# Performance work log

Hardware: AMD Instinct MI355X
Metric: run time of the kernel (lower is better)

Reference implementation:

```python
"""Hybrid parallel-branch diffusion backbone: DEPTH layers over latent tokens with a context prefix.

Inputs:
  x      (BATCH, SEQ, D_MODEL)      noisy latent tokens on a flattened grid (row = t // GRID_W, col = t % GRID_W)
  c      (BATCH, D_MODEL)           per-sample conditioning vector (timestep + pooled condition)
  ctx    (BATCH, CTX_LEN, D_MODEL)  context tokens (no grid, no position)
  c_ctx  (D_MODEL,)                 learned constant conditioning vector for context tokens
  per-layer parameters stacked along a leading DEPTH axis.
Output:
  (BATCH, SEQ, D_MODEL) latent stream after the final RMSNorm.

Each layer: adaLN-modulated RMSNorm -> one combined input projection whose columns feed four parallel
mixers (GQA attention with qk-RMSNorm and 2-D axial rotary, short gated conv, grouped 2-D Fourier
mixing, multi-scale centred pooling) plus four per-channel sigmoid branch gates -> per-branch
projections to D_MODEL -> gated sum -> one output projection -> adaLN gate + residual; then an
adaLN-modulated ConvFFN (gated MLP with centred depthwise width-3 conv) + residual. Context tokens go
through the same weights, modulated by c_ctx, and only read context; latent queries attend to latent
plus all context keys in one softmax.
"""
import jax, jax.numpy as jnp
from jax import lax

D_MODEL = 1024
BATCH = 8
SEQ = 2048
DEPTH = 2

CTX_LEN = 256
GRID_W = 64
NORM_EPS = 1e-6

N_HEADS = 8
N_KV_HEADS = 2
HEAD_DIM = 64
Q_GROUP = N_HEADS // N_KV_HEADS
Q_WIDTH = N_HEADS * HEAD_DIM
KV_WIDTH = N_KV_HEADS * HEAD_DIM
ROPE_THETA = 10000.0
AXIS_PAIRS = HEAD_DIM // 4
Q_BLOCK = 128

SC_WIDTH = 256
FOURIER_GROUPS = 4
FOURIER_WIDTH = 256
FOURIER_GROUP = FOURIER_WIDTH // FOURIER_GROUPS
POOL_WINDOWS = (2, 4, 8, 16)
POOL_WIDTH = 256
POOL_GROUP = POOL_WIDTH // len(POOL_WINDOWS)

N_BRANCHES = 4
D_FF = 2816

OFF_Q = 0
OFF_K = OFF_Q + Q_WIDTH
OFF_V = OFF_K + KV_WIDTH
OFF_SC = OFF_V + KV_WIDTH
OFF_F = OFF_SC + 3 * SC_WIDTH
OFF_P = OFF_F + FOURIER_WIDTH
OFF_G = OFF_P + POOL_WIDTH
IN_WIDTH = OFF_G + N_BRANCHES * D_MODEL


def rmsnorm(x, g):
    xf = x.astype(jnp.float32)
    y = xf * lax.rsqrt(jnp.mean(xf * xf, axis=-1, keepdims=True) + NORM_EPS)
    return (y * g.astype(jnp.float32)).astype(x.dtype)


def adaln(cvec, w_mod, b_mod):
    m = jax.nn.silu(cvec) @ w_mod + b_mod
    return m.reshape(cvec.shape[0], 6, D_MODEL)


def modulate(h, shift, scale):
    return h * (1.0 + scale[:, None, :]) + shift[:, None, :]


def dwconv3(x, w):
    xp = jnp.pad(x, ((0, 0), (1, 1), (0, 0)))
    return xp[:, :-2] * w[0] + xp[:, 1:-1] * w[1] + xp[:, 2:] * w[2]


def axial_rope(n):
    rows = n // GRID_W
    row = jnp.repeat(jnp.arange(rows), GRID_W).astype(jnp.float32)
    col = jnp.tile(jnp.arange(GRID_W), rows).astype(jnp.float32)
    inv = ROPE_THETA ** (-jnp.arange(AXIS_PAIRS, dtype=jnp.float32) / AXIS_PAIRS)
    ang = jnp.stack([row[:, None] * inv, col[:, None] * inv], axis=1)
    ang = ang[None, :, None, :, None, :]
    return jnp.cos(ang), jnp.sin(ang)


def apply_rope(x, cos, sin):
    b, n, h, _ = x.shape
    xr = x.astype(jnp.float32).reshape(b, n, h, 2, 2, AXIS_PAIRS)
    rot = jnp.concatenate([-xr[..., 1:2, :], xr[..., 0:1, :]], axis=-2)
    return (xr * cos + rot * sin).reshape(b, n, h, HEAD_DIM).astype(x.dtype)


def kv_heads(z_kv, k_gain):
    b, n, _ = z_kv.shape
    k = rmsnorm(z_kv[..., :KV_WIDTH].reshape(b, n, N_KV_HEADS, HEAD_DIM), k_gain)
    v = z_kv[..., KV_WIDTH:].reshape(b, n, N_KV_HEADS, HEAD_DIM)
    return k, v


def attend_blocked(q, k, v):
    b, n, _, _ = q.shape
    nb = n // Q_BLOCK
    qb = q.reshape(b, nb, Q_BLOCK, N_KV_HEADS, Q_GROUP, HEAD_DIM).transpose(1, 0, 2, 3, 4, 5)
    scale = HEAD_DIM ** -0.5

    def one_block(qq):
        s = jnp.einsum("bqkgd,bskd->bkgqs", qq, k).astype(jnp.float32) * scale
        p = jax.nn.softmax(s, axis=-1).astype(v.dtype)
        return jnp.einsum("bkgqs,bskd->bqkgd", p, v)

    o = lax.map(one_block, qb)
    return o.transpose(1, 0, 2, 3, 4, 5).reshape(b, n, Q_WIDTH)


def pool_minus_identity(x):
    _, n, _ = x.shape
    xf = x.astype(jnp.float32)
    cs = jnp.pad(jnp.cumsum(xf, axis=1), ((0, 0), (1, 0), (0, 0)))
    t = jnp.arange(n)
    outs = []
    for gi, w in enumerate(POOL_WINDOWS):
        left, right = (w - 1) // 2, w // 2
        lo = jnp.maximum(t - left, 0)
        hi = jnp.minimum(t + right + 1, n)
        sl = slice(gi * POOL_GROUP, (gi + 1) * POOL_GROUP)
        csg = cs[..., sl]
        cnt = (hi - lo).astype(jnp.float32)[None, :, None]
        mean = (jnp.take(csg, hi, axis=1) - jnp.take(csg, lo, axis=1)) / cnt
        outs.append(mean - xf[..., sl])
    return jnp.concatenate(outs, axis=-1).astype(x.dtype)


def token_mixers(z, k, v, q_gain, conv_sc, pool_mat, pool_scale,
                 w_br_attn, w_br_sc, w_br_f, w_br_p, w_out, rope, ctx_kv):
    b, n, _ = z.shape
    q = rmsnorm(z[..., OFF_Q:OFF_K].reshape(b, n, N_HEADS, HEAD_DIM), q_gain)
    if rope is not None:
        cos, sin = rope
        q = apply_rope(q, cos, sin)
        k = apply_rope(k, cos, sin)
    if ctx_kv is not None:
        k = jnp.concatenate([k, ctx_kv[0]], axis=1)
        v = jnp.concatenate([v, ctx_kv[1]], axis=1)
    o_attn = attend_blocked(q, k, v) @ w_br_attn
    zs = z[..., OFF_SC:OFF_F]
    gb, gc, xs = zs[..., :SC_WIDTH], zs[..., SC_WIDTH:2 * SC_WIDTH], zs[..., 2 * SC_WIDTH:]
    o_sc = (gb * dwconv3(gc * xs, conv_sc)) @ w_br_sc
    xg = z[..., OFF_F:OFF_P].astype(jnp.float32).reshape(b, n, FOURIER_GROUPS, FOURIER_GROUP)
    xfour = jnp.fft.fft2(xg, axes=(1, 3), norm="ortho").real.astype(z.dtype).reshape(b, n, FOURIER_WIDTH)
    o_f = xfour @ w_br_f
    pooled = pool_minus_identity(z[..., OFF_P:OFF_G]).reshape(b, n, len(POOL_WINDOWS), POOL_GROUP)
    yp = jnp.einsum("bngc,gcd->bngd", pooled, pool_mat).reshape(b, n, POOL_WIDTH) * pool_scale
    o_p = yp @ w_br_p
    g = jax.nn.sigmoid(z[..., OFF_G:].reshape(b, n, N_BRANCHES, D_MODEL))
    y = g[:, :, 0] * o_attn + g[:, :, 1] * o_sc + g[:, :, 2] * o_f + g[:, :, 3] * o_p
    return y @ w_out


def conv_ffn(h, w_up, conv_w, w_down):
    u = dwconv3(h @ w_up, conv_w)
    a, bval = u[..., :D_FF], u[..., D_FF:]
    return (jax.nn.silu(a) * bval) @ w_down


def setup_inputs(seed: int = 0) -> dict:
    key = jax.random.key(seed)
    ks = jax.random.split(key, 24)
    f32 = jnp.float32

    def nrm(k, shape, scale):
        return jax.random.normal(k, shape, f32) * scale

    L, D = DEPTH, D_MODEL
    return {
        "x": nrm(ks[0], (BATCH, SEQ, D), 1.0),
        "c": nrm(ks[1], (BATCH, D), 1.0),
        "ctx": nrm(ks[2], (BATCH, CTX_LEN, D), 1.0),
        "c_ctx": nrm(ks[3], (D,), 1.0),
        "w_mod": nrm(ks[4], (L, D, 6 * D), 0.5 * D ** -0.5),
        "b_mod": nrm(ks[5], (L, 6 * D), 0.02),
        "norm1": 1.0 + nrm(ks[6], (L, D), 0.02),
        "norm2": 1.0 + nrm(ks[7], (L, D), 0.02),
        "w_in": nrm(ks[8], (L, D, IN_WIDTH), D ** -0.5),
        "conv_sc": nrm(ks[9], (L, 3, SC_WIDTH), 3 ** -0.5),
        "qk_gain": 1.0 + nrm(ks[10], (L, 2, HEAD_DIM), 0.02),
        "pool_mat": nrm(ks[11], (L, len(POOL_WINDOWS), POOL_GROUP, POOL_GROUP), POOL_GROUP ** -0.5),
        "pool_scale": 1.0 + nrm(ks[12], (L, POOL_WIDTH), 0.02),
        "w_br_attn": nrm(ks[13], (L, Q_WIDTH, D), Q_WIDTH ** -0.5),
        "w_br_sc": nrm(ks[14], (L, SC_WIDTH, D), SC_WIDTH ** -0.5),
        "w_br_f": nrm(ks[15], (L, FOURIER_WIDTH, D), FOURIER_WIDTH ** -0.5),
        "w_br_p": nrm(ks[16], (L, POOL_WIDTH, D), POOL_WIDTH ** -0.5),
        "w_out": nrm(ks[17], (L, D, D), D ** -0.5),
        "w_up": nrm(ks[18], (L, D, 2 * D_FF), D ** -0.5),
        "w_conv_ffn": nrm(ks[19], (L, 3, 2 * D_FF), 3 ** -0.5),
        "w_down": nrm(ks[20], (L, D_FF, D), D_FF ** -0.5),
        "final_norm": 1.0 + nrm(ks[21], (D,), 0.02),
    }


def reference(x, c, ctx, c_ctx, w_mod, b_mod, norm1, norm2, w_in, conv_sc, qk_gain, pool_mat,
              pool_scale, w_br_attn, w_br_sc, w_br_f, w_br_p, w_out, w_up, w_conv_ffn, w_down, final_norm):
    rope = axial_rope(x.shape[1])
    lat, cx = x, ctx
    for l in range(DEPTH):
        m_lat = adaln(c, w_mod[l], b_mod[l])
        m_ctx = adaln(c_ctx[None], w_mod[l], b_mod[l])
        q_gain, k_gain = qk_gain[l, 0], qk_gain[l, 1]
        mixer_params = (q_gain, conv_sc[l], pool_mat[l], pool_scale[l],
                        w_br_attn[l], w_br_sc[l], w_br_f[l], w_br_p[l], w_out[l])
        last = l == DEPTH - 1

        hc = modulate(rmsnorm(cx, norm1[l]), m_ctx[:, 0], m_ctx[:, 1])
        if last:
            kc, vc = kv_heads(hc @ w_in[l][:, OFF_K:OFF_SC], k_gain)
        else:
            zc = hc @ w_in[l]
            kc, vc = kv_heads(zc[..., OFF_K:OFF_SC], k_gain)

        hl = modulate(rmsnorm(lat, norm1[l]), m_lat[:, 0], m_lat[:, 1])
        zl = hl @ w_in[l]
        kl, vl = kv_heads(zl[..., OFF_K:OFF_SC], k_gain)
        lat = lat + m_lat[:, 2][:, None, :] * token_mixers(zl, kl, vl, *mixer_params, rope, (kc, vc))
        hf = modulate(rmsnorm(lat, norm2[l]), m_lat[:, 3], m_lat[:, 4])
        lat = lat + m_lat[:, 5][:, None, :] * conv_ffn(hf, w_up[l], w_conv_ffn[l], w_down[l])

        if not last:
            cx = cx + m_ctx[:, 2][:, None, :] * token_mixers(zc, kc, vc, *mixer_params, None, None)
            hfc = modulate(rmsnorm(cx, norm2[l]), m_ctx[:, 3], m_ctx[:, 4])
            cx = cx + m_ctx[:, 5][:, None, :] * conv_ffn(hfc, w_up[l], w_conv_ffn[l], w_down[l])
    return rmsnorm(lat, final_norm)
```

## Files before the change

### kernel.hip

```cpp
#include <hip/hip_runtime.h>
#include <hip/hip_cooperative_groups.h>
#include <cstdio>
#include <cstdint>
namespace cg = cooperative_groups;

#define LAS __attribute__((address_space(3)))
#define DI __device__ __forceinline__
typedef unsigned short bf16_t;
typedef short bf16x8 __attribute__((ext_vector_type(8)));
typedef short s16x4 __attribute__((ext_vector_type(4)));
typedef float f32x4 __attribute__((ext_vector_type(4)));
typedef float f32x2_t __attribute__((ext_vector_type(2)));
typedef float f32x16 __attribute__((ext_vector_type(16)));
typedef unsigned u32x4 __attribute__((ext_vector_type(4)));
typedef unsigned u32x2 __attribute__((ext_vector_type(2)));
typedef __bf16 bf16x2_t __attribute__((ext_vector_type(2)));

constexpr int D = 1024, SEQ = 2048, NB = 8, CTXL = 256;
constexpr int ML = NB * SEQ;
constexpr int MC = NB * CTXL;
constexpr int MT = ML + MC;
constexpr int INW = 6144, DFF = 2816, UPW = 5632;
constexpr int NZ = 6400;
constexpr int SKV = SEQ + CTXL;
constexpr float EPS = 1e-6f;

constexpr size_t MiB = 1u << 20;
constexpr size_t WS_CTL = 0;
constexpr size_t WS_MODS = 64 * 1024;
constexpr size_t MODS_BYTES = 2 * 9 * 6144 * 4;
constexpr size_t WS_ROPE = 1 * MiB;
constexpr size_t WS_CX = 2 * MiB;
constexpr size_t WS_FML = 10 * MiB;
constexpr size_t WS_FMC = 26 * MiB;
constexpr size_t WS_WIN = 27 * MiB;
constexpr size_t WS_WBR = WS_WIN + (size_t)NZ * 1024 * 2;
constexpr size_t WS_WOUT = 42 * MiB;
constexpr size_t WS_H = 44 * MiB;
constexpr size_t WS_ACT4 = 44 * MiB;
constexpr size_t WS_ZQ = 89 * MiB;
constexpr size_t WS_ZS = 107 * MiB;
constexpr size_t WS_ZP = 134 * MiB;
constexpr size_t WS_KB = 143 * MiB;
constexpr size_t WS_VT = WS_KB + (size_t)NB * 2 * SKV * 64 * 2;
constexpr size_t WS_YTL = 152 * MiB;
constexpr size_t WS_YTC = 168 * MiB;
constexpr size_t WS_G8 = 170 * MiB;
constexpr size_t WS_PY = 134 * MiB;
constexpr size_t WS_Y = 89 * MiB;
constexpr size_t WS_ACT = 89 * MiB;
constexpr size_t WS_CXP = 190 * MiB;
constexpr size_t WS_WUP = 226 * MiB;
constexpr size_t WS_WDN = 237 * MiB;
constexpr size_t WS_RAW = 243 * MiB;
constexpr size_t WS_END = 256 * MiB;
static_assert(WS_WBR + 1024 * 1280 * 2 <= WS_WOUT && WS_VT + (size_t)NB * 2 * SKV * 64 * 2 <= WS_YTL, "ws map");
static_assert(WS_G8 + (size_t)MT * 4096 <= WS_WDN + 6 * MiB && WS_RAW + 288ull * 4 * UPW * 2 <= WS_END, "ws map");
static_assert(WS_ACT + (size_t)MT * DFF * 2 <= WS_WUP, "ws map");

constexpr int LDS_BYTES = 131072 + 4096;
#define REP_P2 1
#define REP_DFT 1
#define REP_ATTN 1
#define REP_SCP 1
#define REP_P4 1
#define REP_P7 1
#define REP_NORM 1

DI unsigned cvtpk(float lo, float hi) { f32x2_t v = {lo, hi}; bf16x2_t b = __builtin_convertvector(v, bf16x2_t); return __builtin_bit_cast(unsigned, b); }
DI float bflo(unsigned u) { return __uint_as_float(u << 16); }
DI float bfhi(unsigned u) { return __uint_as_float(u & 0xffff0000u); }
DI float wave_sum(float v) {
#pragma unroll
    for (int o = 1; o < 64; o <<= 1) v += __shfl_xor(v, o);
    return v;
}
DI int tid_() { int t; asm volatile("v_mov_b32 %0, %1" : "=v"(t) : "v"((int)threadIdx.x)); return t; }
DI float sigmoidf_(float v) { return 1.0f / (1.0f + __expf(-v)); }

struct Params { const float* in[22]; float* out; unsigned char* ws; };
typedef const __attribute__((address_space(4))) Params* KP;
DI KP getp() { KP q = (KP)__builtin_amdgcn_kernarg_segment_ptr(); asm volatile("" : "+s"(q)); return q; }

namespace pg8 {
constexpr int BM = 256, BK = 64, HALF = 128, HTB = HALF * BK * 2, STAGE_BYTES = 8 * HTB, NXCD = 8, WGM = 8;
DI int lds_byte(int r, int c) { const int st = (r >> 4) * 2 + (c >> 5), rr = r & 15, cc = c & 31, ob = rr * 64 + cc * 2; return st * 1024 + (ob ^ (((ob >> 9) & 1) << 5)); }
DI void stage_rc(int b, int& R, int& C) { const int st = b / 1024, sb = b % 1024, swz = sb ^ (((sb >> 9) & 1) << 5); R = (st >> 1) * 16 + swz / 64; C = (st & 1) * 32 + (swz % 64) / 2; }
DI int perm32(int rho) { const int n = rho >> 4, i = rho & 15; return 8 * (i >> 2) + 4 * n + (i & 3); }

struct Unit { int pm, pn, koff, nt, tag; };
struct Gemm { const bf16_t* A; const bf16_t* Bt; int lda, ldb; };

struct Sched {
    int nM, nN, nwg, G, c, nx, xpm0, xpn, sub, nt, xs;
    DI void init(int nM_, int nN_, int G_, int c_, int nt_) { nM = nM_; nN = nN_; nwg = nM * nN; G = G_; c = c_; nx = 0; xpm0 = 0; xpn = 0; sub = 1; nt = nt_; xs = 0; }
    DI bool next(int i, Unit& u) const {
        int ti = i, s = 0;
        if (sub == 4) { ti = i >> 2; s = i & 3; }
        const long L = (long)ti * G + c;
        if (L < nwg) {
            int wgid = (int)L; { const int q = nwg / NXCD, r = nwg % NXCD, xcd = wgid % NXCD, off = wgid / NXCD; wgid = (xcd < r ? xcd * (q + 1) : r * (q + 1) + (xcd - r) * q) + off; }
            const int nig = WGM * nN, gid = wgid / nig, fm = gid * WGM, gsz = (nM - fm) < WGM ? (nM - fm) : WGM;
            u.pm = fm + ((wgid % nig) % gsz); u.pn = (wgid % nig) / gsz;
        } else if (L - nwg < nx) {
            const int j = (int)(L - nwg);
            if (xs == 3) { const int t = j / 24; u.pm = 64 + t; u.pn = j - 24 * t; u.tag = 0; u.koff = 0; u.nt = nt; return true; }
            if (xs == 4) { u.pm = 64 + j; u.pn = 24; u.tag = 0; u.koff = 0; u.nt = nt; return true; }
            if (xs > 0) {
                const int tile = j >> 2, ks = j & 3; u.pm = 64 + (tile >> 2); u.pn = tile & 3; u.tag = 1 + ks;
                if (xs == 1) { u.koff = ks * 256; u.nt = 4; } else { u.koff = (ks == 0 ? 0 : ks == 1 ? 12 : ks == 2 ? 24 : 34) * 64; u.nt = ks < 2 ? 12 : 10; }
                return true;
            }
            u.pm = xpm0 + j; u.pn = xpn;
        }
        else return false;
        if (sub == 4) { u.tag = s; u.koff = (s == 0) ? 0 : 256 + 256 * s; u.nt = (s == 0) ? 8 : 4; }
        else { u.tag = 0; u.koff = 0; u.nt = nt; }
        return true;
    }
};

typedef f32x4 Acc[2][2][4][2];
DI void zero_acc(Acc& acc) {
#pragma unroll
    for (int a = 0; a < 2; ++a)
#pragma unroll
        for (int b = 0; b < 2; ++b)
#pragma unroll
            for (int m = 0; m < 4; ++m)
#pragma unroll
                for (int n = 0; n < 2; ++n) acc[a][b][m][n] = (f32x4){0.f, 0.f, 0.f, 0.f};
}

template <class Epi, bool ALIGN_EPI>
DI void gemm_phase(LAS unsigned char* lds, const Gemm g, const Sched& S, const Epi& E) {
    int tid; asm volatile("v_mov_b32 %0, %1" : "=v"(tid) : "v"((int)threadIdx.x));
    const int wid = __builtin_amdgcn_readfirstlane(tid >> 6), lane = tid & 63, wr = wid >> 2, wc = wid & 3, fr = lane & 15, fq = lane >> 4;
    unsigned voffA[2], voffB[2];
#pragma unroll
    for (int i = 0; i < 2; ++i) { int R, C; stage_rc(tid * 16 + i * 8192, R, C); const int Rb = Epi::PERM ? ((R & ~31) + perm32(R & 31)) : R;
        voffA[i] = (unsigned)(R * g.lda + C) * 2u; voffB[i] = (unsigned)(Rb * g.ldb + C) * 2u; }
    const size_t kstep = (size_t)(BK * 2);
    const size_t hstepA = (size_t)HALF * g.lda * 2, hstepB = (size_t)HALF * g.ldb * 2;
    const size_t tstepA = 2 * hstepA, tstepB = 2 * hstepB;
    const unsigned ldsw = (unsigned)wid * 1024u;
    const int aoff = lds_byte(wr * 64 + fr, fq * 8), boff = lds_byte(wc * 32 + fr, fq * 8);
#define PG8_SA(b, h) (((b) * 2 + (h)) * HTB)
#define PG8_SB(b, h) ((4 + (b) * 2 + (h)) * HTB)
#define PG8_STAGE(bufoff, gbase, voff) do { _Pragma("unroll") for (int _i = 0; _i < 2; ++_i) \
        __builtin_amdgcn_global_load_lds((const unsigned*)((const char*)(gbase) + (voff)[_i]), (LAS unsigned*)(lds + (bufoff) + ldsw + _i * 8192), 16, 0, 0); } while (0)
#define PG8_LDA(dst, b, h) do { _Pragma("unroll") for (int m = 0; m < 4; ++m) _Pragma("unroll") for (int k = 0; k < 2; ++k) dst[m][k] = *(const LAS bf16x8*)(lds + PG8_SA(b, h) + aoff + m * 2048 + k * 1024); } while (0)
#define PG8_LDB(dst, b, h) do { _Pragma("unroll") for (int n = 0; n < 2; ++n) _Pragma("unroll") for (int k = 0; k < 2; ++k) dst[n][k] = *(const LAS bf16x8*)(lds + PG8_SB(b, h) + boff + n * 2048 + k * 1024); } while (0)
#define PG8_MMA(ai, bj, At, Bt) do { __builtin_amdgcn_s_setprio(1); _Pragma("unroll") for (int m = 0; m < 4; ++m) _Pragma("unroll") for (int n = 0; n < 2; ++n) _Pragma("unroll") for (int k = 0; k < 2; ++k) \
        acc[ai][bj][m][n] = __builtin_amdgcn_mfma_f32_16x16x32_bf16(Bt[n][k], At[m][k], acc[ai][bj][m][n], 0, 0, 0); __builtin_amdgcn_s_setprio(0); } while (0)
#define PG8_WAIT_V(n) asm volatile("s_waitcnt vmcnt(" #n ")" ::: "memory")
#define PG8_WAIT_L(n) asm volatile("s_waitcnt lgkmcnt(" #n ")" ::: "memory")
#define PG8_BAR __builtin_amdgcn_s_barrier()
#define PG8_SCHED __builtin_amdgcn_sched_barrier(0)
    Unit cur, nxt; int ui = 0;
    if (!S.next(0, cur)) return;
    Acc acc;
    { int l2; asm volatile("v_mov_b32 %0, %1" : "=v"(l2) : "v"(lane)); E.init(acc, cur, wr, wc, l2 & 15, l2 >> 4); }
    PG8_WAIT_V(0);
    bf16x8 At[4][2], B0[2][2], B1[2][2];
    const char* cA = (const char*)g.A + (size_t)cur.pm * tstepA + (size_t)cur.koff * 2; const char* cB = (const char*)g.Bt + (size_t)cur.pn * tstepB + (size_t)cur.koff * 2;
    PG8_STAGE(PG8_SB(0, 0), cB, voffB); PG8_STAGE(PG8_SB(0, 1), cB + hstepB, voffB); PG8_STAGE(PG8_SA(0, 0), cA, voffA); PG8_STAGE(PG8_SA(0, 1), cA + hstepA, voffA);
    if (wr == 1) PG8_BAR;
    PG8_WAIT_V(2); PG8_BAR;
    PG8_STAGE(PG8_SB(1, 0), cB + kstep, voffB); PG8_STAGE(PG8_SA(1, 0), cA + kstep, voffA); PG8_STAGE(PG8_SB(1, 1), cB + hstepB + kstep, voffB);
    PG8_WAIT_V(6); PG8_BAR;
    for (;;) {
        const bool has_next = S.next(ui + 1, nxt);
        const char* nA = has_next ? (const char*)g.A + (size_t)nxt.pm * tstepA + (size_t)nxt.koff * 2 : cA;
        const char* nB = has_next ? (const char*)g.Bt + (size_t)nxt.pn * tstepB + (size_t)nxt.koff * 2 : cB;
        const int nt = cur.nt;
        for (int t = 0; t < nt; t += 2) {
            const bool last = (t == nt - 2);
            const char* a1 = cA + (size_t)(t + 1) * kstep;
            const char* a2 = last ? nA : cA + (size_t)(t + 2) * kstep; const char* b2 = last ? nB : cB + (size_t)(t + 2) * kstep;
            const char* a3 = a2 + kstep; const char* b3 = b2 + kstep;
            PG8_LDB(B0, 0, 0); PG8_LDB(B1, 0, 1); PG8_SCHED; PG8_LDA(At, 0, 0); PG8_STAGE(PG8_SA(1, 1), a1 + hstepA, voffA);
            PG8_WAIT_V(8); PG8_WAIT_L(0); PG8_BAR; PG8_MMA(0, 0, At, B0); PG8_MMA(0, 1, At, B1); PG8_BAR; PG8_SCHED;
            PG8_LDA(At, 0, 1); PG8_STAGE(PG8_SB(0, 0), b2, voffB); PG8_STAGE(PG8_SB(0, 1), b2 + hstepB, voffB); PG8_STAGE(PG8_SA(0, 0), a2, voffA);
            PG8_WAIT_V(8); PG8_WAIT_L(0); PG8_BAR; PG8_MMA(1, 0, At, B0); PG8_MMA(1, 1, At, B1); PG8_BAR; PG8_SCHED;
            PG8_LDB(B0, 1, 0); PG8_LDB(B1, 1, 1); PG8_SCHED; PG8_LDA(At, 1, 0); PG8_STAGE(PG8_SA(0, 1), a2 + hstepA, voffA);
            PG8_WAIT_V(8); PG8_WAIT_L(0); PG8_BAR; PG8_MMA(0, 0, At, B0); PG8_MMA(0, 1, At, B1); PG8_BAR; PG8_SCHED;
            PG8_LDA(At, 1, 1); PG8_STAGE(PG8_SB(1, 0), b3, voffB); PG8_STAGE(PG8_SB(1, 1), b3 + hstepB, voffB); PG8_STAGE(PG8_SA(1, 0), a3, voffA);
            PG8_WAIT_V(8); PG8_WAIT_L(0); PG8_BAR; PG8_MMA(1, 0, At, B0); PG8_MMA(1, 1, At, B1); PG8_BAR; PG8_SCHED;
        }
        if constexpr (ALIGN_EPI) { if (wr == 0) PG8_BAR; }
        int l2; asm volatile("v_mov_b32 %0, %1" : "=v"(l2) : "v"(lane));
        E(acc, cur, wr, wc, l2 & 15, l2 >> 4);
        if (!has_next) break;
        E.init(acc, nxt, wr, wc, l2 & 15, l2 >> 4);
        cur = nxt; cA = nA; cB = nB; ++ui;
        if constexpr (ALIGN_EPI) { if (wr == 1) PG8_BAR; }
    }
    PG8_WAIT_V(0);
    if constexpr (!ALIGN_EPI) { if (wr == 0) PG8_BAR; }
    PG8_BAR;
#undef PG8_SA
#undef PG8_SB
#undef PG8_STAGE
#undef PG8_LDA
#undef PG8_LDB
#undef PG8_MMA
#undef PG8_WAIT_V
#undef PG8_WAIT_L
#undef PG8_BAR
#undef PG8_SCHED
}
}
using pg8::Acc; using pg8::Unit;

struct EpiZ {
    static constexpr bool PERM = false;
    bf16_t *ZQ, *ZS, *ZP, *KB, *VT, *YTL, *YTC; unsigned char* G8;
    const float *ropec, *ropes, *qg, *kg;
    DI void init(Acc& acc, const Unit&, int, int, int, int) const { pg8::zero_acc(acc); }
    DI void operator()(Acc& acc, const Unit& u, int wr, int wc, int fr, int fq) const {
        const bool isctx = u.pm >= 64;
        const int pn = u.pn;
        if (pn <= 2) {
            if (pn == 2 && wc >= 2) {
                const int g = wc - 2;
#pragma unroll
                for (int ai = 0; ai < 2; ++ai)
#pragma unroll
                    for (int m = 0; m < 4; ++m) {
                        const int r = u.pm * 256 + ai * 128 + wr * 64 + m * 16 + fr;
                        int b, pos; if (!isctx) { b = r >> 11; pos = r & 2047; } else { const int rc = r - ML; b = rc >> 8; pos = SEQ + (rc & 255); }
                        bf16_t* vb = VT + ((size_t)(b * 2 + g) * 64) * SKV + pos;
#pragma unroll
                        for (int bj = 0; bj < 2; ++bj)
#pragma unroll
                            for (int n = 0; n < 2; ++n) {
                                const f32x4 v = acc[ai][bj][m][n];
                                const unsigned p0 = cvtpk(v[0], v[1]), p1 = cvtpk(v[2], v[3]);
                                const int e = 32 * bj + 16 * n + 4 * fq;
                                vb[(size_t)(e + 0) * SKV] = (bf16_t)(p0 & 0xffff); vb[(size_t)(e + 1) * SKV] = (bf16_t)(p0 >> 16);
                                vb[(size_t)(e + 2) * SKV] = (bf16_t)(p1 & 0xffff); vb[(size_t)(e + 3) * SKV] = (bf16_t)(p1 >> 16);
                            }
                    }
                return;
            }
            const bool isq = pn < 2;
            const float* gain = isq ? qg : kg;
            const float osc = isq ? (0.125f * 1.4426950408889634f) : 1.0f;
#pragma unroll
            for (int ai = 0; ai < 2; ++ai)
#pragma unroll
                for (int m = 0; m < 4; ++m) {
                    const int r = u.pm * 256 + ai * 128 + wr * 64 + m * 16 + fr;
                    float ss = 0.f;
#pragma unroll
                    for (int bj = 0; bj < 2; ++bj)
#pragma unroll
                        for (int n = 0; n < 2; ++n) { const f32x4 v = acc[ai][bj][m][n]; ss += (v[0] * v[0] + v[1] * v[1]) + (v[2] * v[2] + v[3] * v[3]); }
                    ss += __shfl_xor(ss, 16); ss += __shfl_xor(ss, 32);
                    const float rinv = rsqrtf(ss * (1.0f / 64.0f) + EPS) * osc;
                    int b, pos, t = 0; if (!isctx) { b = r >> 11; pos = r & 2047; t = pos; } else { const int rc = r - ML; b = rc >> 8; pos = SEQ + (rc & 255); }
                    bf16_t* dst;
                    if (isq) dst = ZQ + (size_t)r * 512 + (pn * 4 + wc) * 64;
                    else dst = KB + ((size_t)(b * 2 + wc) * SKV + pos) * 64;
#pragma unroll
                    for (int bj = 0; bj < 2; ++bj) {
                        const f32x4 g0 = *(const f32x4*)(gain + 32 * bj + 4 * fq), g1 = *(const f32x4*)(gain + 32 * bj + 16 + 4 * fq);
                        f32x4 x0 = acc[ai][bj][m][0] * rinv * g0, x1 = acc[ai][bj][m][1] * rinv * g1;
                        if (!isctx) {
                            const f32x4 cs = *(const f32x4*)(ropec + (t * 2 + bj) * 16 + 4 * fq), sn = *(const f32x4*)(ropes + (t * 2 + bj) * 16 + 4 * fq);
                            const f32x4 o0 = x0 * cs - x1 * sn, o1 = x1 * cs + x0 * sn; x0 = o0; x1 = o1;
                        }
                        u32x2 w0, w1; w0.x = cvtpk(x0[0], x0[1]); w0.y = cvtpk(x0[2], x0[3]); w1.x = cvtpk(x1[0], x1[1]); w1.y = cvtpk(x1[2], x1[3]);
                        *(u32x2*)(dst + 32 * bj + 4 * fq) = w0; *(u32x2*)(dst + 32 * bj + 16 + 4 * fq) = w1;
                    }
                }
            return;
        }
#pragma unroll
        for (int ai = 0; ai < 2; ++ai)
#pragma unroll
            for (int m = 0; m < 4; ++m) {
                const int r = u.pm * 256 + ai * 128 + wr * 64 + m * 16 + fr;
                int b, t; if (!isctx) { b = r >> 11; t = r & 2047; } else { const int rc = r - ML; b = rc >> 8; t = rc & 255; }
#pragma unroll
                for (int bj = 0; bj < 2; ++bj)
#pragma unroll
                    for (int n = 0; n < 2; ++n) {
                        const f32x4 v = acc[ai][bj][m][n];
                        const int c = 128 * bj + 32 * wc + 16 * n + 4 * fq;
                        if (pn >= 9) {
                            unsigned w = 0;
#pragma unroll
                            for (int x = 0; x < 4; ++x) { const float s = sigmoidf_(v[x]); int q = (int)(s * 256.0f); q = q > 255 ? 255 : (q < 0 ? 0 : q); w |= (unsigned)q << (8 * x); }
                            *(unsigned*)(G8 + (size_t)r * 4096 + (pn - 9) * 256 + c) = w;
                        } else if (pn <= 5) {
                            u32x2 w; w.x = cvtpk(v[0], v[1]); w.y = cvtpk(v[2], v[3]);
                            *(u32x2*)(ZS + (size_t)r * 768 + (pn - 3) * 256 + c) = w;
                        } else if (pn == 8) {
                            u32x2 w; w.x = cvtpk(v[0], v[1]); w.y = cvtpk(v[2], v[3]);
                            *(u32x2*)(ZP + (size_t)r * 256 + c) = w;
                        } else {
                            const int cs = pn - 6;
                            const unsigned p0 = cvtpk(v[0], v[1]), p1 = cvtpk(v[2], v[3]);
                            bf16_t* y; size_t st;
                            if (!isctx) { y = YTL + ((size_t)(b * 256 + c) * 4096) + cs * 2048 + t; st = 4096; }
                            else { y = YTC + ((size_t)(b * 256 + c) * 512) + cs * 256 + t; st = 512; }
                            y[0] = (bf16_t)(p0 & 0xffff); y[st] = (bf16_t)(p0 >> 16); y[2 * st] = (bf16_t)(p1 & 0xffff); y[3 * st] = (bf16_t)(p1 >> 16);
                        }
                    }
            }
    }
};

struct EpiDft {
    static constexpr bool PERM = true;
    bf16_t* ACT4; int rowbase, nrows;
    DI void init(Acc& acc, const Unit&, int, int, int, int) const { pg8::zero_acc(acc); }
    DI void operator()(Acc& acc, const Unit& u, int wr, int wc, int fr, int fq) const {
#pragma unroll
        for (int ai = 0; ai < 2; ++ai)
#pragma unroll
            for (int m = 0; m < 4; ++m) {
                const int r = rowbase + u.pn * nrows + u.pm * 256 + ai * 128 + wr * 64 + m * 16 + fr;
#pragma unroll
                for (int bj = 0; bj < 2; ++bj) {
                    const f32x4 v0 = acc[ai][bj][m][0], v1 = acc[ai][bj][m][1];
                    u32x4 w; w.x = cvtpk(v0[0], v0[1]); w.y = cvtpk(v0[2], v0[3]); w.z = cvtpk(v1[0], v1[1]); w.w = cvtpk(v1[2], v1[3]);
                    *(u32x4*)(ACT4 + (size_t)r * 1280 + 768 + 128 * bj + 32 * wc + 8 * fq) = w;
                }
            }
    }
};

struct EpiBr {
    static constexpr bool PERM = true;
    const unsigned char* G8; bf16_t* Y; unsigned char* PY;
    DI void init(Acc& acc, const Unit&, int, int, int, int) const { pg8::zero_acc(acc); }
    DI void operator()(Acc& acc, const Unit& u, int wr, int wc, int fr, int fq) const {
        const unsigned char* ub = G8 + ((size_t)u.pm * 256 + wr * 64) * 4096 + u.tag * 1024 + u.pn * 256 + 32 * wc;
        const unsigned lo = (unsigned)(fr * 4096 + 8 * fq);
        unsigned char* pyb = PY + (size_t)((wr * 4 + wc) * 64 + fr + 16 * fq) * 16;
        bf16_t* yb = Y + ((size_t)u.pm * 256 + wr * 64) * 1024 + u.pn * 256 + 32 * wc;
        const unsigned yo = (unsigned)(fr * 1024 + 8 * fq);
#pragma unroll
        for (int ai = 0; ai < 2; ++ai) {
            u32x2 gw[4][2];
#pragma unroll
            for (int m = 0; m < 4; ++m)
#pragma unroll
                for (int bj = 0; bj < 2; ++bj) gw[m][bj] = *(const u32x2*)(ub + ((ai * 128 + m * 16) * 4096 + bj * 128) + lo);
#pragma unroll
            for (int m = 0; m < 4; ++m)
#pragma unroll
                for (int bj = 0; bj < 2; ++bj) {
                    f32x4 v[2];
#pragma unroll
                    for (int n = 0; n < 2; ++n) { const unsigned w = n ? gw[m][bj].y : gw[m][bj].x;
#pragma unroll
                        for (int x = 0; x < 4; ++x) { const float gq = ((float)((w >> (8 * x)) & 255u) + 0.5f) * (1.0f / 256.0f); v[n][x] = acc[ai][bj][m][n][x] * gq; } }
                    unsigned char* pp = pyb + (size_t)(((ai * 4 + m) * 2 + bj) * 512) * 16;
                    if (u.tag != 0) {
                        const u32x4 pv = *(const u32x4*)pp;
                        v[0][0] += bflo(pv.x); v[0][1] += bfhi(pv.x); v[0][2] += bflo(pv.y); v[0][3] += bfhi(pv.y);
                        v[1][0] += bflo(pv.z); v[1][1] += bfhi(pv.z); v[1][2] += bflo(pv.w); v[1][3] += bfhi(pv.w);
                    }
                    u32x4 w; w.x = cvtpk(v[0][0], v[0][1]); w.y = cvtpk(v[0][2], v[0][3]); w.z = cvtpk(v[1][0], v[1][1]); w.w = cvtpk(v[1][2], v[1][3]);
                    if (u.tag != 3) *(u32x4*)pp = w;
                    else *(u32x4*)(yb + ((ai * 128 + m * 16) * 1024 + bj * 128) + yo) = w;
                }
        }
    }
};

struct EpiRes {
    static constexpr bool PERM = false;
    const float* srcL; float* dstL; const float* srcC; float* dstC; const float* gates; float* cxp;
    DI void init(Acc& acc, const Unit&, int, int, int, int) const { pg8::zero_acc(acc); }
    DI void operator()(Acc& acc, const Unit& u, int wr, int wc, int fr, int fq) const {
        const bool isctx = u.pm >= 64;
        const size_t rb = isctx ? ((size_t)(u.pm - 64) * 256 + wr * 64) : ((size_t)u.pm * 256 + wr * 64);
        const float* sb = (isctx ? srcC : srcL) + rb * D + u.pn * 256 + 32 * wc;
        float* db = (isctx ? dstC : dstL) + rb * D + u.pn * 256 + 32 * wc;
        const float* gb = gates + (size_t)(isctx ? 8 : (u.pm >> 3)) * 6144 + u.pn * 256 + 32 * wc;
        const unsigned lo = (unsigned)(fr * D + 4 * fq), go = (unsigned)(4 * fq);
        if (u.tag >= 2) {
            float* pb = cxp + (size_t)(u.tag - 2) * MC * D + rb * D + u.pn * 256 + 32 * wc;
#pragma unroll
            for (int ai = 0; ai < 2; ++ai)
#pragma unroll
                for (int m = 0; m < 4; ++m)
#pragma unroll
                    for (int bj = 0; bj < 2; ++bj)
#pragma unroll
                        for (int n = 0; n < 2; ++n) {
                            const int co = (ai * 128 + m * 16) * D + bj * 128 + n * 16;
                            const f32x4 gg = *(const f32x4*)(gb + (bj * 128 + n * 16) + go);
                            *(f32x4*)(pb + co + lo) = gg * acc[ai][bj][m][n];
                        }
            return;
        }
#pragma unroll
        for (int ai = 0; ai < 2; ++ai)
#pragma unroll
            for (int m = 0; m < 4; ++m) {
#pragma unroll
                for (int bj = 0; bj < 2; ++bj)
#pragma unroll
                    for (int n = 0; n < 2; ++n) {
                        const int co = (ai * 128 + m * 16) * D + bj * 128 + n * 16;
                        const f32x4 s = *(const f32x4*)(sb + co + lo), gg = *(const f32x4*)(gb + (bj * 128 + n * 16) + go);
                        *(f32x4*)(db + co + lo) = s + gg * acc[ai][bj][m][n];
                    }
                if (m == 3) asm volatile("" ::: "memory");
            }
    }
};

struct EpiUp {
    static constexpr bool PERM = true;
    bf16_t* ACT; bf16_t* RAW; const float* wconv;
    DI void init(Acc& acc, const Unit&, int, int, int, int) const { pg8::zero_acc(acc); }
    DI void operator()(Acc& acc, const Unit& u, int wr, int wc, int fr, int fq) const {
        const int lane = fr + 16 * fq;
        const int jl = 32 * wc + 8 * fq;
        const int ja = u.pn * 128 + jl;
        bf16_t* ab = ACT + ((size_t)u.pm * 256 + wr * 64) * DFF + u.pn * 128 + 32 * wc;
        const unsigned alo = (unsigned)(fr * DFF + 8 * fq);
#pragma unroll
        for (int ai = 0; ai < 2; ++ai) {
            const int rbase = u.pm * 256 + ai * 128 + wr * 64;
#pragma unroll
            for (int m = 0; m < 4; m += 3) {
                const bool dump = (m == 0) ? (fr < 2) : (fr >= 14);
                if (dump) {
                    const int slot = (m == 0) ? (2 + fr) : (fr - 14);
                    bf16_t* rw = RAW + ((size_t)(rbase >> 6) * 4 + slot) * UPW;
#pragma unroll
                    for (int bj = 0; bj < 2; ++bj) {
                        const f32x4 v0 = acc[ai][bj][m][0], v1 = acc[ai][bj][m][1];
                        u32x4 w; w.x = cvtpk(v0[0], v0[1]); w.y = cvtpk(v0[2], v0[3]); w.z = cvtpk(v1[0], v1[1]); w.w = cvtpk(v1[2], v1[3]);
                        *(u32x4*)(rw + bj * DFF + ja) = w;
                    }
                }
            }
#pragma unroll
            for (int n = 0; n < 2; ++n) {
#pragma unroll
                for (int xp = 0; xp < 2; ++xp) {
                    float act[4][2];
#pragma unroll
                    for (int xx = 0; xx < 2; ++xx) {
                        const int x = 2 * xp + xx;
                        float ca[4], cb[4];
#pragma unroll
                        for (int bj = 0; bj < 2; ++bj) {
                            const float* wp = wconv + bj * DFF + ja + 4 * n + x;
                            const float w0 = wp[0], w1 = wp[UPW], w2 = wp[2 * UPW];
                            float R[4], L[4];
#pragma unroll
                            for (int m = 0; m < 4; ++m) { const int vi = __float_as_int(acc[ai][bj][m][n][x]);
                                R[m] = __int_as_float(__builtin_amdgcn_update_dpp(vi, vi, 0x121, 0xF, 0xF, false));
                                L[m] = __int_as_float(__builtin_amdgcn_update_dpp(vi, vi, 0x12F, 0xF, 0xF, false)); }
#pragma unroll
                            for (int m = 0; m < 4; ++m) {
                                const float up = (fr > 0) ? R[m] : (m > 0 ? R[m > 0 ? m - 1 : 0] : 0.f);
                                const float dn = (fr < 15) ? L[m] : (m < 3 ? L[m < 3 ? m + 1 : 3] : 0.f);
                                const float cv = w0 * up + w1 * acc[ai][bj][m][n][x] + w2 * dn;
                                if (bj == 0) ca[m] = cv; else cb[m] = cv;
                            }
                        }
#pragma unroll
                        for (int m = 0; m < 4; ++m) act[m][xx] = ca[m] * sigmoidf_(ca[m]) * cb[m];
                    }
#pragma unroll
                    for (int m = 0; m < 4; ++m) {
                        const bool skip = (m == 0 && fr == 0) || (m == 3 && fr == 15);
                        if (!skip) *(unsigned*)(ab + ((ai * 128 + m * 16) * DFF + 4 * n + 2 * xp) + alo) = cvtpk(act[m][0], act[m][1]);
                    }
                    asm volatile("" ::: "memory");
                }
            }
        }
    }
};

DI void transpose_item(const float* W, int ldn, int k0, int n0, bf16_t* WT, int drow0, int ldd, int koff, LAS float* scr, int lane) {
#pragma unroll 8
    for (int i = 0; i < 32; ++i) { const int kk = 2 * i + (lane >> 5); scr[kk * 33 + (lane & 31)] = W[(size_t)(k0 + kk) * ldn + n0 + (lane & 31)]; }
    asm volatile("s_waitcnt lgkmcnt(0)" ::: "memory");
    const int c = lane & 7;
#pragma unroll
    for (int j = 0; j < 4; ++j) { const int n = (lane >> 3) + 8 * j; const LAS float* s = scr + (8 * c) * 33 + n;
        u32x4 o; o.x = cvtpk(s[0 * 33], s[1 * 33]); o.y = cvtpk(s[2 * 33], s[3 * 33]); o.z = cvtpk(s[4 * 33], s[5 * 33]); o.w = cvtpk(s[6 * 33], s[7 * 33]);
        *(u32x4*)(WT + (size_t)(drow0 + n) * ldd + koff + k0 + 8 * c) = o; }
    asm volatile("s_waitcnt lgkmcnt(0)" ::: "memory");
}
DI int win_dest(int n0) {
    if (n0 < 768) { const int tile = n0 >> 8, within = n0 & 255, hd = within >> 6, e = within & 63; return tile * 256 + 128 * (e >> 5) + 32 * hd + (e & 31); }
    if (n0 < 1536) return n0;
    if (n0 < 1792) return -1;
    return n0 + 256;
}
DI int wup_dest(int n0) { if (n0 < DFF) return 256 * (n0 >> 7) + (n0 & 127); const int j = n0 - DFF; return 256 * (j >> 7) + 128 + (j & 127); }

DI void conv_mixer(int l, LAS unsigned char* lds, int G) {
    KP q = getp(); unsigned char* ws = q->ws;
    const int tid = tid_(), lane = tid & 63, wave = tid >> 6;
    const int gw = blockIdx.x * 8 + wave, NGW = G * 8;
    LAS float* scr = (LAS float*)(lds + wave * 8448);
    bf16_t* WinT = (bf16_t*)(ws + WS_WIN); bf16_t* WbrT = (bf16_t*)(ws + WS_WBR); bf16_t* WoutT = (bf16_t*)(ws + WS_WOUT);
    const float* w_in = q->in[8] + (size_t)l * D * INW;
    constexpr int I_IN = 16 * 192, I_BA = 8 * 32, I_BS = 4 * 32, I_O = 16 * 32;
    constexpr int NIT = I_IN + I_BA + 2 * I_BS + I_O;
    for (int it = gw; it < NIT; it += NGW) {
        int r = it;
        if (r < I_IN) { const int kb = r / 192, nb = r % 192, n0 = nb * 32, d = win_dest(n0); if (d >= 0) transpose_item(w_in, INW, kb * 64, n0, WinT, d, 1024, 0, scr, lane); continue; } r -= I_IN;
        if (r < I_BA) { const int kb = r / 32, nb = r % 32; transpose_item(q->in[13] + (size_t)l * 512 * D, D, kb * 64, nb * 32, WbrT, nb * 32, 1280, 0, scr, lane); continue; } r -= I_BA;
        if (r < I_BS) { const int kb = r / 32, nb = r % 32; transpose_item(q->in[14] + (size_t)l * 256 * D, D, kb * 64, nb * 32, WbrT, nb * 32, 1280, 512, scr, lane); continue; } r -= I_BS;
        if (r < I_BS) { const int kb = r / 32, nb = r % 32; transpose_item(q->in[15] + (size_t)l * 256 * D, D, kb * 64, nb * 32, WbrT, nb * 32, 1280, 768, scr, lane); continue; } r -= I_BS;
        { const int kb = r / 32, nb = r % 32; transpose_item(q->in[17] + (size_t)l * D * D, D, kb * 64, nb * 32, WoutT, nb * 32, 1024, 0, scr, lane); }
    }
    __syncthreads();
    LAS float* tab = (LAS float*)(lds + 8 * 8448);
    if (tid < 64) { float s, c; sincospif((float)tid * (1.0f / 32.0f), &s, &c); tab[tid] = c; tab[64 + tid] = s; }
    __syncthreads();
    const int gt = blockIdx.x * 512 + tid, NGT = G * 512;
    for (int e = gt; e < 512 * 1024; e += NGT) {
        const int k = e & 1023, nrow = e >> 10, cs = nrow >> 8, g = (nrow >> 6) & 3, k2 = nrow & 63;
        const float* src = w_in + (size_t)k * INW + 1536 + g * 64;
        const LAS float* tb = tab + cs * 64;
        float a = 0.f;
#pragma unroll 4
        for (int c4 = 0; c4 < 16; ++c4) { const f32x4 v = *(const f32x4*)(src + 4 * c4);
#pragma unroll
            for (int x = 0; x < 4; ++x) a += v[x] * tb[(k2 * (4 * c4 + x)) & 63]; }
        WinT[(size_t)(1536 + nrow) * 1024 + k] = (bf16_t)(cvtpk(a * 0.125f, 0.f) & 0xffff);
    }
    const float* pm = q->in[11] + (size_t)l * 4 * 64 * 64; const float* psc = q->in[12] + (size_t)l * 256; const float* wp = q->in[16] + (size_t)l * 256 * D;
    for (int e = gt; e < 256 * 1024; e += NGT) {
        const int n = e & 1023, gc = e >> 10, g = gc >> 6;
        float a = 0.f;
#pragma unroll 8
        for (int d = 0; d < 64; ++d) a += pm[(size_t)gc * 64 + d] * psc[g * 64 + d] * wp[(size_t)(g * 64 + d) * D + n];
        WbrT[(size_t)n * 1280 + 1024 + gc] = (bf16_t)(cvtpk(a, 0.f) & 0xffff);
    }
    __syncthreads();
}

DI void conv_ffn(int l, LAS unsigned char* lds, int G) {
    KP q = getp(); unsigned char* ws = q->ws;
    const int tid = tid_(), lane = tid & 63, wave = tid >> 6;
    const int gw = blockIdx.x * 8 + wave, NGW = G * 8;
    LAS float* scr = (LAS float*)(lds + wave * 8448);
    bf16_t* WupT = (bf16_t*)(ws + WS_WUP); bf16_t* WdnT = (bf16_t*)(ws + WS_WDN);
    constexpr int I_U = 16 * 176, I_D = 44 * 32;
    for (int it = gw; it < I_U + I_D; it += NGW) {
        int r = it;
        if (r < I_U) { const int kb = r / 176, nb = r % 176, n0 = nb * 32; transpose_item(q->in[18] + (size_t)l * D * UPW, UPW, kb * 64, n0, WupT, wup_dest(n0), 1024, 0, scr, lane); continue; } r -= I_U;
        { const int kb = r / 32, nb = r % 32; transpose_item(q->in[20] + (size_t)l * DFF * D, D, kb * 64, nb * 32, WdnT, nb * 32, DFF, 0, scr, lane); }
    }
}

DI void norm_rows2(const float* x0, const float* x1, const float* gain, const float* md0, const float* md1, int si, bf16_t* o0, bf16_t* o1, int lane, const float* part, float* wb) {
    const f32x4* xr0 = (const f32x4*)x0 + lane; const f32x4* xr1 = (const f32x4*)x1 + lane;
    f32x4 v0[4], v1[4]; float s0 = 0.f, s1 = 0.f;
#pragma unroll
    for (int j = 0; j < 4; ++j) { v0[j] = xr0[64 * j]; v1[j] = xr1[64 * j]; }
    if (part) {
#pragma unroll
        for (int pi = 0; pi < 3; ++pi) { const f32x4* p0 = (const f32x4*)(part + (size_t)pi * MC * D) + lane;
#pragma unroll
            for (int j = 0; j < 4; ++j) { v0[j] += p0[64 * j]; v1[j] += p0[256 + 64 * j]; } }
        f32x4* w0 = (f32x4*)wb + lane;
#pragma unroll
        for (int j = 0; j < 4; ++j) { w0[64 * j] = v0[j]; w0[256 + 64 * j] = v1[j]; }
    }
#pragma unroll
    for (int j = 0; j < 4; ++j) { s0 += (v0[j][0] * v0[j][0] + v0[j][1] * v0[j][1]) + (v0[j][2] * v0[j][2] + v0[j][3] * v0[j][3]); s1 += (v1[j][0] * v1[j][0] + v1[j][1] * v1[j][1]) + (v1[j][2] * v1[j][2] + v1[j][3] * v1[j][3]); }
    const float r0 = rsqrtf(wave_sum(s0) * (1.0f / D) + EPS), r1 = rsqrtf(wave_sum(s1) * (1.0f / D) + EPS);
#pragma unroll
    for (int j = 0; j < 4; ++j) {
        const int c = 256 * j + 4 * lane;
        const f32x4 g = *(const f32x4*)(gain + c);
        const f32x4 sh0 = *(const f32x4*)(md0 + si * 1024 + c), sc0 = *(const f32x4*)(md0 + (si + 1) * 1024 + c);
        const f32x4 sh1 = *(const f32x4*)(md1 + si * 1024 + c), sc1 = *(const f32x4*)(md1 + (si + 1) * 1024 + c);
        const f32x4 h0 = ((v0[j] * r0) * g) * (1.0f + sc0) + sh0, h1 = ((v1[j] * r1) * g) * (1.0f + sc1) + sh1;
        u32x2 w0; w0.x = cvtpk(h0[0], h0[1]); w0.y = cvtpk(h0[2], h0[3]);
        u32x2 w1; w1.x = cvtpk(h1[0], h1[1]); w1.y = cvtpk(h1[2], h1[3]);
        *(u32x2*)(o0 + c) = w0; *(u32x2*)(o1 + c) = w1;
    }
}
DI void norm_phase(const float* srcL, const float* srcC, bool do_ctx, const float* gain, const float* mods, int si, bf16_t* H, int G, const float* cxp, float* cxw) {
    const int tid = tid_(), lane = tid & 63, wave = tid >> 6;
    const int gw = blockIdx.x * 8 + wave, NGW = G * 8;
    const int nrows = do_ctx ? MT : ML;
    for (int r = 2 * gw; r < nrows; r += 2 * NGW) {
        const float *x0, *x1, *md0, *md1;
        if (r < ML) { x0 = srcL + (size_t)r * D; md0 = mods + (size_t)(r >> 11) * 6144; x1 = x0 + D; md1 = md0; }
        else { x0 = srcC + (size_t)(r - ML) * D; md0 = mods + (size_t)8 * 6144; x1 = x0 + D; md1 = md0; }
        const bool pc = (r >= ML) && cxp;
        norm_rows2(x0, x1, gain, md0, md1, si, H + (size_t)r * D, H + (size_t)(r + 1) * D, lane, pc ? cxp + (size_t)(r - ML) * D : nullptr, pc ? cxw + (size_t)(r - ML) * D : nullptr);
    }
}

DI void attn_qk(f32x16& p0, f32x16& p1, const LAS unsigned char* kl, const bf16x8 (&qf)[4], int r32, int h) {
    constexpr int PITCH = 144;
#pragma unroll
    for (int i = 0; i < 16; ++i) { p0[i] = 0.f; p1[i] = 0.f; }
#pragma unroll
    for (int s = 0; s < 4; ++s) {
        const bf16x8 ka = *(const LAS bf16x8*)(kl + r32 * PITCH + (16 * s + 8 * h) * 2);
        const bf16x8 kb2 = *(const LAS bf16x8*)(kl + (32 + r32) * PITCH + (16 * s + 8 * h) * 2);
        p0 = __builtin_amdgcn_mfma_f32_32x32x16_bf16(ka, qf[s], p0, 0, 0, 0);
        p1 = __builtin_amdgcn_mfma_f32_32x32x16_bf16(kb2, qf[s], p1, 0, 0, 0);
    }
}
#define ATTN_ITER(FAST, t, PC0, PC1, PN0, PN1, KW, VW, KL, VL) do { \
        const int cur = (t) & 1; \
        if ((t) + 3 < nkt) KL = *(const u32x4*)(kbase + ((size_t)((t) + 3) * 64 + srow) * 64 + sch * 8); \
        if ((t) + 2 < nkt) VL = *(const u32x4*)(vbase + (size_t)srow * SKV + ((t) + 2) * 64 + sch * 8); \
        if ((t) + 1 < nkt) attn_qk(PN0, PN1, lds + (cur ^ 1) * TB, qf, r32, h); \
        if (FAST) {                                           \
            f32x2_t rs = {0.f, 0.f}; \
            _Pragma("unroll") for (int i = 0; i < 16; i += 2) { \
                f32x2_t a0, a1; \
                a0.x = __builtin_amdgcn_exp2f(PC0[i]); a0.y = __builtin_amdgcn_exp2f(PC0[i + 1]); a1.x = __builtin_amdgcn_exp2f(PC1[i]); a1.y = __builtin_amdgcn_exp2f(PC1[i + 1]); \
                PC0[i] = a0.x; PC0[i + 1] = a0.y; PC1[i] = a1.x; PC1[i + 1] = a1.y; rs += a0 + a1; } \
            l_run += rs.x + rs.y; \
        } else { \
        float mx0 = fmaxf(PC0[0], PC1[0]), mx1 = fmaxf(PC0[1], PC1[1]); \
        _Pragma("unroll") for (int i = 2; i < 16; i += 2) { mx0 = fmaxf(mx0, fmaxf(PC0[i], PC1[i])); mx1 = fmaxf(mx1, fmaxf(PC0[i + 1], PC1[i + 1])); } \
        float mx = fmaxf(mx0, mx1); \
        mx = fmaxf(mx, __shfl_xor(mx, 32)); \
        const float m_new = fmaxf(m_run, mx); \
        const float alpha = __builtin_amdgcn_exp2f(m_run - m_new); \
        m_run = m_new; \
        const f32x2_t mm = {m_new, m_new}; \
        f32x2_t rs = {0.f, 0.f}; \
        _Pragma("unroll") for (int i = 0; i < 16; i += 2) { \
            f32x2_t a0 = (f32x2_t){PC0[i], PC0[i + 1]} - mm, a1 = (f32x2_t){PC1[i], PC1[i + 1]} - mm; \
            a0.x = __builtin_amdgcn_exp2f(a0.x); a0.y = __builtin_amdgcn_exp2f(a0.y); a1.x = __builtin_amdgcn_exp2f(a1.x); a1.y = __builtin_amdgcn_exp2f(a1.y); \
            PC0[i] = a0.x; PC0[i + 1] = a0.y; PC1[i] = a1.x; PC1[i + 1] = a1.y; rs += a0 + a1; } \
        l_run = l_run * alpha + (rs.x + rs.y); \
        _Pragma("unroll") for (int i = 0; i < 16; ++i) { o0[i] *= alpha; o1[i] *= alpha; } \
        } \
        const LAS unsigned char* vl = lds + 2 * TB + cur * TB; \
        _Pragma("unroll") for (int kb = 0; kb < 2; ++kb) \
        _Pragma("unroll") for (int s2 = 0; s2 < 2; ++s2) { \
                u32x4 pw; \
                if (kb == 0) { pw.x = cvtpk(PC0[8 * s2 + 0], PC0[8 * s2 + 1]); pw.y = cvtpk(PC0[8 * s2 + 2], PC0[8 * s2 + 3]); pw.z = cvtpk(PC0[8 * s2 + 4], PC0[8 * s2 + 5]); pw.w = cvtpk(PC0[8 * s2 + 6], PC0[8 * s2 + 7]); } \
                else { pw.x = cvtpk(PC1[8 * s2 + 0], PC1[8 * s2 + 1]); pw.y = cvtpk(PC1[8 * s2 + 2], PC1[8 * s2 + 3]); pw.z = cvtpk(PC1[8 * s2 + 4], PC1[8 * s2 + 5]); pw.w = cvtpk(PC1[8 * s2 + 6], PC1[8 * s2 + 7]); } \
                const bf16x8 pb = __builtin_bit_cast(bf16x8, pw); \
                const int kk = 32 * kb + 16 * s2 + 4 * h; \
                { const u32x2 lo = *(const LAS u32x2*)(vl + r32 * PITCH + kk * 2), hi = *(const LAS u32x2*)(vl + r32 * PITCH + (kk + 8) * 2); \
                  u32x4 vw; vw.x = lo.x; vw.y = lo.y; vw.z = hi.x; vw.w = hi.y; \
                  o0 = __builtin_amdgcn_mfma_f32_32x32x16_bf16(__builtin_bit_cast(bf16x8, vw), pb, o0, 0, 0, 0); } \
                { const u32x2 lo = *(const LAS u32x2*)(vl + (32 + r32) * PITCH + kk * 2), hi = *(const LAS u32x2*)(vl + (32 + r32) * PITCH + (kk + 8) * 2); \
                  u32x4 vw; vw.x = lo.x; vw.y = lo.y; vw.z = hi.x; vw.w = hi.y; \
                  o1 = __builtin_amdgcn_mfma_f32_32x32x16_bf16(__builtin_bit_cast(bf16x8, vw), pb, o1, 0, 0, 0); } \
            } \
        if ((t) + 2 < nkt) *(LAS u32x4*)(lds + cur * TB + soff) = KW;                   \
        if ((t) + 1 < nkt) *(LAS u32x4*)(lds + 2 * TB + (cur ^ 1) * TB + soff) = VW;    \
        __syncthreads(); \
    } while (0)

DI void attn_unit(LAS unsigned char* lds, const bf16_t* ZQ, const bf16_t* KB, const bf16_t* VT, bf16_t* ACT4, int b, int g, int qrow0, int key0, int nkt, bool fast) {
    const int tid = tid_(), wave = tid >> 6, lane = tid & 63, r32 = lane & 31, h = lane >> 5;
    const int head = g * 4 + (wave >> 1);
    const int qrow = qrow0 + (wave & 1) * 32 + r32;
    constexpr int PITCH = 144, TB = 64 * PITCH;
    bf16x8 qf[4];
#pragma unroll
    for (int s = 0; s < 4; ++s) qf[s] = *(const bf16x8*)(ZQ + (size_t)qrow * 512 + head * 64 + 16 * s + 8 * h);
    f32x16 o0, o1;
#pragma unroll
    for (int i = 0; i < 16; ++i) { o0[i] = 0.f; o1[i] = 0.f; }
    float m_run = -1e30f, l_run = 0.f;
    const bf16_t* kbase = KB + ((size_t)(b * 2 + g) * SKV + key0) * 64;
    const bf16_t* vbase = VT + ((size_t)(b * 2 + g) * 64) * SKV + key0;
    const int srow = tid >> 3, sch = tid & 7;
    const unsigned soff = (unsigned)(srow * PITCH + sch * 16);
    u32x4 kA = *(const u32x4*)(kbase + (size_t)srow * 64 + sch * 8);
    u32x4 vA = *(const u32x4*)(vbase + (size_t)srow * SKV + sch * 8);
    u32x4 kB = *(const u32x4*)(kbase + ((size_t)64 + srow) * 64 + sch * 8);
    u32x4 vB;
    __syncthreads();
    *(LAS u32x4*)(lds + soff) = kA;
    *(LAS u32x4*)(lds + 2 * TB + soff) = vA;
    *(LAS u32x4*)(lds + TB + soff) = kB;
    if (nkt > 2) kA = *(const u32x4*)(kbase + ((size_t)128 + srow) * 64 + sch * 8);
    vA = *(const u32x4*)(vbase + (size_t)srow * SKV + 64 + sch * 8);
    vB = vA; kB = kA;
    __syncthreads();
    f32x16 pa0, pa1, pb0, pb1;
    attn_qk(pa0, pa1, lds, qf, r32, h);
#pragma unroll
    for (int i = 0; i < 16; ++i) { pb0[i] = 0.f; pb1[i] = 0.f; }
    if (fast) {
#pragma nounroll
        for (int t = 0; t < nkt; t += 2) {
            ATTN_ITER(true, t, pa0, pa1, pb0, pb1, kA, vA, kB, vB);
            ATTN_ITER(true, t + 1, pb0, pb1, pa0, pa1, kB, vB, kA, vA);
        }
    } else {
#pragma nounroll
        for (int t = 0; t < nkt; t += 2) {
            ATTN_ITER(false, t, pa0, pa1, pb0, pb1, kA, vA, kB, vB);
            ATTN_ITER(false, t + 1, pb0, pb1, pa0, pa1, kB, vB, kA, vA);
        }
    }
    const float lt = l_run + __shfl_xor(l_run, 32);
    const float inv = 1.0f / lt;
    bf16_t* orow = ACT4 + (size_t)qrow * 1280 + head * 64;
#pragma unroll
    for (int g4 = 0; g4 < 4; ++g4) {
        u32x2 w; w.x = cvtpk(o0[4 * g4] * inv, o0[4 * g4 + 1] * inv); w.y = cvtpk(o0[4 * g4 + 2] * inv, o0[4 * g4 + 3] * inv);
        *(u32x2*)(orow + 8 * g4 + 4 * h) = w;
        u32x2 w2; w2.x = cvtpk(o1[4 * g4] * inv, o1[4 * g4 + 1] * inv); w2.y = cvtpk(o1[4 * g4 + 2] * inv, o1[4 * g4 + 3] * inv);
        *(u32x2*)(orow + 32 + 8 * g4 + 4 * h) = w2;
    }
}

DI void scpool_phase(const bf16_t* ZS, const bf16_t* ZP, bf16_t* ACT4, const float* convw, int nrows, int G) {
    const int tid = tid_(), lane = tid & 63, wave = tid >> 6;
    int gw = blockIdx.x * 8 + wave, NGW = G * 8;
    for (int r = gw; r < nrows; r += NGW) {
        int t, N; if (r < ML) { t = r & 2047; N = SEQ; } else { t = (r - ML) & 255; N = CTXL; }
        if (lane < 32) {
            const int c = lane * 8;
            float a[8];
#pragma unroll
            for (int j = 0; j < 8; ++j) a[j] = 0.f;
#pragma unroll
            for (int dt = -1; dt <= 1; ++dt) {
                if (t + dt >= 0 && t + dt < N) {
                    const bf16_t* row = ZS + (size_t)(r + dt) * 768;
                    const u32x4 gc = *(const u32x4*)(row + 256 + c), xs = *(const u32x4*)(row + 512 + c);
                    const f32x4 w0 = *(const f32x4*)(convw + (dt + 1) * 256 + c), w1 = *(const f32x4*)(convw + (dt + 1) * 256 + c + 4);
                    a[0] += w0[0] * bflo(gc.x) * bflo(xs.x); a[1] += w0[1] * bfhi(gc.x) * bfhi(xs.x);
                    a[2] += w0[2] * bflo(gc.y) * bflo(xs.y); a[3] += w0[3] * bfhi(gc.y) * bfhi(xs.y);
                    a[4] += w1[0] * bflo(gc.z) * bflo(xs.z); a[5] += w1[1] * bfhi(gc.z) * bfhi(xs.z);
                    a[6] += w1[2] * bflo(gc.w) * bflo(xs.w); a[7] += w1[3] * bfhi(gc.w) * bfhi(xs.w);
                }
            }
            const u32x4 gb = *(const u32x4*)(ZS + (size_t)r * 768 + c);
            u32x4 w; w.x = cvtpk(bflo(gb.x) * a[0], bfhi(gb.x) * a[1]); w.y = cvtpk(bflo(gb.y) * a[2], bfhi(gb.y) * a[3]);
            w.z = cvtpk(bflo(gb.z) * a[4], bfhi(gb.z) * a[5]); w.w = cvtpk(bflo(gb.w) * a[6], bfhi(gb.w) * a[7]);
            *(u32x4*)(ACT4 + (size_t)r * 1280 + 512 + c) = w;
        } else {
            const int c = (lane - 32) * 8, gi = c >> 6, wdw = 2 << gi, left = (wdw - 1) >> 1, right = wdw >> 1;
            const int lo = (t - left) > 0 ? (t - left) : 0, hi = (t + right + 1) < N ? (t + right + 1) : N;
            float a[8];
#pragma unroll
            for (int j = 0; j < 8; ++j) a[j] = 0.f;
            u32x4 pv[16];
#pragma unroll
            for (int i = 0; i < 16; ++i) { int tt = lo + i; tt = tt < hi ? tt : (hi - 1); pv[i] = *(const u32x4*)(ZP + (size_t)(r - t + tt) * 256 + c); }
#pragma unroll
            for (int i = 0; i < 16; ++i) if (lo + i < hi) {
                const u32x4 v = pv[i];
                a[0] += bflo(v.x); a[1] += bfhi(v.x); a[2] += bflo(v.y); a[3] += bfhi(v.y); a[4] += bflo(v.z); a[5] += bfhi(v.z); a[6] += bflo(v.w); a[7] += bfhi(v.w);
            }
            const float ic = 1.0f / (float)(hi - lo);
            const u32x4 x = *(const u32x4*)(ZP + (size_t)r * 256 + c);
            u32x4 w; w.x = cvtpk(a[0] * ic - bflo(x.x), a[1] * ic - bfhi(x.x)); w.y = cvtpk(a[2] * ic - bflo(x.y), a[3] * ic - bfhi(x.y));
            w.z = cvtpk(a[4] * ic - bflo(x.z), a[5] * ic - bfhi(x.z)); w.w = cvtpk(a[6] * ic - bflo(x.w), a[7] * ic - bfhi(x.w));
            *(u32x4*)(ACT4 + (size_t)r * 1280 + 1024 + c) = w;
        }
    }
}

DI void fixup_phase(const bf16_t* RAW, bf16_t* ACT, const float* wconv, int nchunks, int G) {
    const int tid = tid_();
    for (int it = blockIdx.x; it < nchunks * 2; it += G) {
        const int ch = it >> 1, which = it & 1;
        const int r = ch * 64 + (which ? 63 : 0);
        int t, N; if (r < ML) { t = r & 2047; N = SEQ; } else { t = (r - ML) & 255; N = CTXL; }
        const bf16_t *up, *mid, *dn;
        if (!which) { up = (t > 0) ? RAW + ((size_t)(ch - 1) * 4 + 1) * UPW : nullptr; mid = RAW + ((size_t)ch * 4 + 2) * UPW; dn = RAW + ((size_t)ch * 4 + 3) * UPW; }
        else { up = RAW + ((size_t)ch * 4 + 0) * UPW; mid = RAW + ((size_t)ch * 4 + 1) * UPW; dn = (t < N - 1) ? RAW + ((size_t)(ch + 1) * 4 + 2) * UPW : nullptr; }
        for (int j = tid; j < DFF; j += 512) {
            const float ua = up ? bflo(up[j]) : 0.f, ub = up ? bflo(up[DFF + j]) : 0.f;
            const float ma = bflo(mid[j]), mb = bflo(mid[DFF + j]);
            const float da = dn ? bflo(dn[j]) : 0.f, db = dn ? bflo(dn[DFF + j]) : 0.f;
            const float ca = wconv[j] * ua + wconv[UPW + j] * ma + wconv[2 * UPW + j] * da;
            const float cb = wconv[DFF + j] * ub + wconv[UPW + DFF + j] * mb + wconv[2 * UPW + DFF + j] * db;
            ACT[(size_t)r * DFF + j] = (bf16_t)(cvtpk(ca * sigmoidf_(ca) * cb, 0.f) & 0xffff);
        }
    }
}

#define XB_TMO      128
#define XB_XCNT(j)  (256  + 64 * (j))
#define XB_XSUB(j)  (1280 + 64 * (j))
#define XB_XGEN(j)  (2304 + 64 * (j))
#define XB_TOP      3328
#define XB_TOPGEN   3392
#define XCD_BAR_WORDS 3456
#define XB_SPIN_CAP (1u << 22)
DI unsigned xb_ld(unsigned* p)              { return __hip_atomic_load(p, __ATOMIC_RELAXED, __HIP_MEMORY_SCOPE_AGENT); }
DI unsigned xb_add(unsigned* p, unsigned v) { return __hip_atomic_fetch_add(p, v, __ATOMIC_RELAXED, __HIP_MEMORY_SCOPE_AGENT); }
DI unsigned xb_xcc_id() { return (unsigned)__builtin_amdgcn_s_getreg((3 << 11) | 20) & 0xFu; }
#define XB_SPIN(cond, bar) do { unsigned _sp = 0; while (cond) { __builtin_amdgcn_s_sleep(1); \
    if ((++_sp & 255u) == 0u) { if (xb_ld(&(bar)[XB_TMO])) break; if (_sp > XB_SPIN_CAP) { atomicAdd(&(bar)[XB_TMO], 1u); break; } } } } while (0)
DI void xcd_barrier_complete(unsigned* bar, unsigned x, unsigned& nloc, unsigned& nx) {
    const unsigned G = gridDim.x * gridDim.y * gridDim.z;
    unsigned sum, cnt, mine, sp = 0u;
    for (;;) {
        sum = 0u; cnt = 0u; mine = 0u;
#pragma unroll
        for (unsigned j = 0; j < 16; ++j) { const unsigned c = xb_ld(&bar[XB_XCNT(j)]); sum += c; cnt += (c > 0u) ? 1u : 0u; mine = (j == x) ? c : mine; }
        if (sum == G) break;
        __builtin_amdgcn_s_sleep(1);
        if ((++sp & 255u) == 0u) { if (xb_ld(&bar[XB_TMO])) break; if (sp > XB_SPIN_CAP) { atomicAdd(&bar[XB_TMO], 1u); break; } }
    }
    nloc = mine > 0u ? mine : 1u; nx = cnt > 0u ? cnt : 1u;
}
DI void xb_post(unsigned* bar) { if (threadIdx.x == 0) (void)xb_add(&bar[XB_XCNT(xb_xcc_id())], 1u); }
DI void xcd_barrier(unsigned* bar, volatile LAS unsigned* st) {
    asm volatile("s_waitcnt vmcnt(0)" ::: "memory");
    __syncthreads();
    if (threadIdx.x == 0) {
        const unsigned x = xb_xcc_id();
        __builtin_amdgcn_s_waitcnt(0);
        unsigned nloc = st[0], nx = st[1];
        if (nloc == 0u) { xcd_barrier_complete(bar, x, nloc, nx); st[0] = nloc; st[1] = nx; }
        const unsigned old = xb_add(&bar[XB_XSUB(x)], 1u);
        const unsigned gen = old / nloc;
        if (old + 1u == (gen + 1u) * nloc) {
            __builtin_amdgcn_fence(__ATOMIC_RELEASE, "agent");
            asm volatile("s_waitcnt vmcnt(0)" ::: "memory");
            const unsigned og = xb_add(&bar[XB_TOP], 1u);
            const unsigned tg = og / nx;
            if (og + 1u == (tg + 1u) * nx) xb_add(&bar[XB_TOPGEN], 1u);
            else XB_SPIN(xb_ld(&bar[XB_TOPGEN]) == tg, bar);
            __builtin_amdgcn_fence(__ATOMIC_ACQUIRE, "agent");
            xb_add(&bar[XB_XGEN(x)], 1u);
            asm volatile("s_waitcnt vmcnt(0)" ::: "memory");
        } else {
            XB_SPIN(xb_ld(&bar[XB_XGEN(x)]) == gen, bar);
            __builtin_amdgcn_fence(__ATOMIC_ACQUIRE, "agent");
            asm volatile("s_waitcnt vmcnt(0)" ::: "memory");
        }
    }
    __syncthreads();
}

DI void ph0(LAS unsigned char* lds) {
    KP q = getp(); unsigned char* ws = q->ws;
    const int tid = tid_(), G = gridDim.x, cu = blockIdx.x, gt = cu * 512 + tid, NGT = G * 512;
    float* MODS = (float*)(ws + WS_MODS);
    float* ROPEC = (float*)(ws + WS_ROPE); float* ROPES = ROPEC + 2048 * 32;
    bf16_t* FML = (bf16_t*)(ws + WS_FML); bf16_t* FMC = (bf16_t*)(ws + WS_FMC);
    LAS float* sm = (LAS float*)lds;
    const float* cvec = q->in[1]; const float* cctx = q->in[3]; const float* w_mod = q->in[4]; const float* b_mod = q->in[5];
    for (int it = cu; it < 192; it += G) {
        const int l = it / 96, rem = it % 96, kc = rem / 12, cb = rem % 12;
        __syncthreads();
        for (int e = tid; e < 9 * 128; e += 512) { const int v = e >> 7, k = kc * 128 + (e & 127); const float cv = (v < 8) ? cvec[v * D + k] : cctx[k]; sm[e] = cv / (1.0f + __expf(-cv)); }
        __syncthreads();
        const int j = cb * 512 + tid;
        float a[9];
#pragma unroll
        for (int v = 0; v < 9; ++v) a[v] = 0.f;
        const float* wp = w_mod + ((size_t)l * D + kc * 128) * INW + j;
#pragma unroll 4
        for (int k = 0; k < 128; ++k) { const float w = wp[(size_t)k * INW];
#pragma unroll
            for (int v = 0; v < 9; ++v) a[v] += sm[v * 128 + k] * w; }
        const float bm = (kc == 0) ? b_mod[l * INW + j] : 0.f;
#pragma unroll
        for (int v = 0; v < 9; ++v) atomicAdd(&MODS[(size_t)(l * 9 + v) * INW + j], a[v] + bm);
    }
    for (int e = gt; e < 2048 * 32; e += NGT) {
        const int t = e >> 5, ax = (e >> 4) & 1, i = e & 15;
        const float pos = (float)(ax ? (t & 63) : (t >> 6));
        const float inv = powf(10000.0f, -(float)i * (1.0f / 16.0f));
        float sn, cs; sincosf(pos * inv, &sn, &cs);
        ROPEC[e] = cs; ROPES[e] = sn;
    }
    for (int e = gt; e < 2048 * 512; e += NGT) {
        const int k1 = e >> 9, c8 = e & 511, part = c8 >> 8, n0 = (c8 & 255) * 8;
        float v[8];
#pragma unroll
        for (int j = 0; j < 8; ++j) { const int mm = (k1 * (n0 + j)) & 2047; float sn, cs; sincospif((float)mm * (1.0f / 1024.0f), &sn, &cs); v[j] = (part ? -sn : cs) * 0.022097086912079608f; }
        u32x4 w; w.x = cvtpk(v[0], v[1]); w.y = cvtpk(v[2], v[3]); w.z = cvtpk(v[4], v[5]); w.w = cvtpk(v[6], v[7]);
        *(u32x4*)(FML + (size_t)k1 * 4096 + part * 2048 + n0) = w;
    }
    for (int e = gt; e < 256 * 64; e += NGT) {
        const int k1 = e >> 6, c8 = e & 63, part = c8 >> 5, n0 = (c8 & 31) * 8;
        float v[8];
#pragma unroll
        for (int j = 0; j < 8; ++j) { const int mm = (k1 * (n0 + j)) & 255; float sn, cs; sincospif((float)mm * (1.0f / 128.0f), &sn, &cs); v[j] = (part ? -sn : cs) * 0.0625f; }
        u32x4 w; w.x = cvtpk(v[0], v[1]); w.y = cvtpk(v[2], v[3]); w.z = cvtpk(v[4], v[5]); w.w = cvtpk(v[6], v[7]);
        *(u32x4*)(FMC + (size_t)k1 * 512 + part * 256 + n0) = w;
    }
}
DI void ph_norm(int l, int which, bool do_ctx) {
    KP q = getp(); unsigned char* ws = q->ws;
    const float* MODS = (const float*)(ws + WS_MODS);
    const float* srcL = (l == 0 && which == 0) ? q->in[0] : (const float*)q->out;
    const float* srcC = (l == 0 && which == 0) ? q->in[2] : (const float*)(ws + WS_CX);
    const bool parts = !(l == 0 && which == 0);
    norm_phase(srcL, srcC, do_ctx, q->in[which ? 7 : 6] + l * D, MODS + (size_t)l * 9 * INW, which ? 3 : 0, (bf16_t*)(ws + WS_H), gridDim.x, parts ? (const float*)(ws + WS_CXP) : nullptr, (float*)(ws + WS_CX));
}
DI void ph2(int l, LAS unsigned char* lds, bool tail) {
    KP q = getp(); unsigned char* ws = q->ws;
    const int G = gridDim.x, cu = blockIdx.x;
    pg8::Gemm g{(const bf16_t*)(ws + WS_H), (const bf16_t*)(ws + WS_WIN), 1024, 1024};
    pg8::Sched S;
    if (tail) { S.init(0, 25, G, (cu + G - 192) % G, 16); S.xs = 4; S.nx = 8; }
    else if (l == 0) { S.init(64, 25, G, cu, 16); S.xs = 3; S.nx = 192; }
    else { S.init(64, 25, G, cu, 16); S.nx = 8; S.xpm0 = 64; S.xpn = 2; }
    float* ROPEC = (float*)(ws + WS_ROPE);
    EpiZ E{(bf16_t*)(ws + WS_ZQ), (bf16_t*)(ws + WS_ZS), (bf16_t*)(ws + WS_ZP), (bf16_t*)(ws + WS_KB), (bf16_t*)(ws + WS_VT), (bf16_t*)(ws + WS_YTL), (bf16_t*)(ws + WS_YTC), ws + WS_G8,
           ROPEC, ROPEC + 2048 * 32, q->in[10] + l * 128, q->in[10] + l * 128 + 64};
    pg8::gemm_phase<EpiZ, true>(lds, g, S, E);
}
DI void ph3_dft(int l, LAS unsigned char* lds) {
    KP q = getp(); unsigned char* ws = q->ws;
    const int G = gridDim.x, cu = blockIdx.x;
    const int nsub = (l == 0) ? 2 : 1;
#pragma nounroll
    for (int j = 0; j < nsub; ++j) {
        pg8::Gemm g; pg8::Sched S; EpiDft E;
        if (j == 0) { g = pg8::Gemm{(const bf16_t*)(ws + WS_FML), (const bf16_t*)(ws + WS_YTL), 4096, 4096}; S.init(8, 8, G, cu, 64); E = EpiDft{(bf16_t*)(ws + WS_ACT4), 0, SEQ}; }
        else { g = pg8::Gemm{(const bf16_t*)(ws + WS_FMC), (const bf16_t*)(ws + WS_YTC), 512, 512}; S.init(1, 8, G, (cu + G - 64) % G, 8); E = EpiDft{(bf16_t*)(ws + WS_ACT4), ML, CTXL}; }
        pg8::gemm_phase<EpiDft, true>(lds, g, S, E);
    }
}
DI void ph3_attn(int l, LAS unsigned char* lds) {
    KP q = getp(); unsigned char* ws = q->ws;
    const int G = gridDim.x, cu = blockIdx.x;
    const bf16_t* ZQ = (const bf16_t*)(ws + WS_ZQ); const bf16_t* KB = (const bf16_t*)(ws + WS_KB); const bf16_t* VT = (const bf16_t*)(ws + WS_VT); bf16_t* ACT4 = (bf16_t*)(ws + WS_ACT4);
    bool fast;
    {
        const int ln = tid_() & 63;
        float gq = fabsf(q->in[10][l * 128 + ln]), gk = fabsf(q->in[10][l * 128 + 64 + ln]);
#pragma unroll
        for (int o = 1; o < 64; o <<= 1) { gq = fmaxf(gq, __shfl_xor(gq, o)); gk = fmaxf(gk, __shfl_xor(gk, o)); }
        const float bound = 11.5416f * gq * gk;
        fast = __builtin_amdgcn_readfirstlane(bound <= 60.0f ? 1 : 0) != 0;
    }
    if (G == 256) {
        if (cu >= 64) {
            const int x = cu & 7, idx = (cu - 64) >> 3;
#pragma nounroll
            for (int u = idx; u < 64; u += 24) { const int a = (2 * x + (u >> 5)) * 32 + (u & 31); attn_unit(lds, ZQ, KB, VT, ACT4, a >> 6, (a >> 5) & 1, (a >> 6) * SEQ + (a & 31) * 64, 0, 36, fast); }
        }
    } else {
#pragma nounroll
        for (int a = cu; a < 512; a += G) attn_unit(lds, ZQ, KB, VT, ACT4, a >> 6, (a >> 5) & 1, (a >> 6) * SEQ + (a & 31) * 64, 0, 36, fast);
    }
    if (l == 0) {
#pragma nounroll
        for (int a = (cu + 64) % G; a < 64; a += G) attn_unit(lds, ZQ, KB, VT, ACT4, a >> 3, (a >> 2) & 1, ML + (a >> 3) * CTXL + (a & 3) * 64, SEQ, 4, fast);
    }
}
DI void ph3_scpool(int l) {
    KP q = getp(); unsigned char* ws = q->ws;
    scpool_phase((const bf16_t*)(ws + WS_ZS), (const bf16_t*)(ws + WS_ZP), (bf16_t*)(ws + WS_ACT4), q->in[9] + l * 768, l == 0 ? MT : ML, gridDim.x);
}
DI void ph4(int l, LAS unsigned char* lds) {
    KP q = getp(); unsigned char* ws = q->ws;
    const int G = gridDim.x, cu = blockIdx.x;
    pg8::Gemm g{(const bf16_t*)(ws + WS_ACT4), (const bf16_t*)(ws + WS_WBR), 1280, 1280};
    pg8::Sched S; S.init(l == 0 ? 72 : 64, 4, G, cu, 8); S.sub = 4;
    EpiBr E{ws + WS_G8, (bf16_t*)(ws + WS_Y), ws + WS_PY + (size_t)cu * 131072};
    pg8::gemm_phase<EpiBr, true>(lds, g, S, E);
}
DI void ph_res(int l, int which, LAS unsigned char* lds) {
    KP q = getp(); unsigned char* ws = q->ws;
    const int G = gridDim.x, cu = blockIdx.x;
    const float* mods = (const float*)(ws + WS_MODS) + (size_t)l * 9 * INW;
    float* OUT = q->out; float* CX = (float*)(ws + WS_CX);
    pg8::Gemm g; pg8::Sched S; EpiRes E;
    if (which == 0) {
        g = pg8::Gemm{(const bf16_t*)(ws + WS_Y), (const bf16_t*)(ws + WS_WOUT), 1024, 1024}; S.init(64, 4, G, cu, 16);
        if (l == 0) { S.xs = 1; S.nx = 128; }
        E = EpiRes{(l == 0) ? q->in[0] : (const float*)OUT, OUT, (l == 0) ? q->in[2] : (const float*)CX, CX, mods + 2 * 1024, (float*)(ws + WS_CXP)};
    } else {
        g = pg8::Gemm{(const bf16_t*)(ws + WS_ACT), (const bf16_t*)(ws + WS_WDN), DFF, DFF}; S.init(64, 4, G, cu, 44);
        if (l == 0) { S.xs = 2; S.nx = 128; }
        E = EpiRes{OUT, OUT, CX, CX, mods + 5 * 1024, (float*)(ws + WS_CXP)};
    }
    pg8::gemm_phase<EpiRes, true>(lds, g, S, E);
}
DI void ph7(int l, LAS unsigned char* lds) {
    KP q = getp(); unsigned char* ws = q->ws;
    const int G = gridDim.x, cu = blockIdx.x;
    pg8::Gemm g{(const bf16_t*)(ws + WS_H), (const bf16_t*)(ws + WS_WUP), 1024, 1024};
    pg8::Sched S; S.init(l == 0 ? 72 : 64, 22, G, cu, 16);
    EpiUp E{(bf16_t*)(ws + WS_ACT), (bf16_t*)(ws + WS_RAW), q->in[19] + (size_t)l * 3 * UPW};
    pg8::gemm_phase<EpiUp, true>(lds, g, S, E);
}
DI void ph7b(int l) {
    KP q = getp(); unsigned char* ws = q->ws;
    fixup_phase((const bf16_t*)(ws + WS_RAW), (bf16_t*)(ws + WS_ACT), q->in[19] + (size_t)l * 3 * UPW, l == 0 ? 288 : 256, gridDim.x);
}
DI void ph_final() {
    KP q = getp();
    const int tid = tid_(), lane = tid & 63, gw = blockIdx.x * 8 + (tid >> 6), NGW = gridDim.x * 8;
    const float* fg = q->in[21]; float* OUT = q->out;
    for (int r = gw; r < ML; r += NGW) {
        f32x4* xr = (f32x4*)(OUT + (size_t)r * D) + lane;
        f32x4 v[4]; float s = 0.f;
#pragma unroll
        for (int j = 0; j < 4; ++j) { v[j] = xr[64 * j]; s += (v[j][0] * v[j][0] + v[j][1] * v[j][1]) + (v[j][2] * v[j][2] + v[j][3] * v[j][3]); }
        const float rstd = rsqrtf(wave_sum(s) * (1.0f / D) + EPS);
#pragma unroll
        for (int j = 0; j < 4; ++j) { const f32x4 gg = *(const f32x4*)(fg + 256 * j + 4 * lane); xr[64 * j] = (v[j] * rstd) * gg; }
    }
}

__global__ void __launch_bounds__(512, 2) mega(Params p) {
    extern __shared__ __attribute__((aligned(16))) unsigned char lds_raw[];
    LAS unsigned char* lds = (LAS unsigned char*)lds_raw;
    cg::grid_group grid = cg::this_grid();
    volatile LAS unsigned* xst = (volatile LAS unsigned*)(lds + 131072 + 64);
    if (threadIdx.x < 2) xst[threadIdx.x] = 0u;
    __syncthreads();
    { KP q = getp(); xb_post((unsigned*)(q->ws + WS_CTL)); }
#define GBAR() do { KP q_ = getp(); xcd_barrier((unsigned*)(q_->ws + WS_CTL), xst); } while (0)
    ph0(lds);
    conv_mixer(0, lds, gridDim.x);
    grid.sync();
    ph_norm(0, 0, true);
    GBAR();
#pragma nounroll
    for (int l = 0; l < 2; ++l) {
        for (int rep = 0; rep < REP_P2; ++rep) ph2(l, lds, false);
        GBAR();
        for (int rep = 0; rep < REP_DFT; ++rep) ph3_dft(l, lds);
        for (int rep = 0; rep < REP_ATTN; ++rep) ph3_attn(l, lds);
        if (l == 0) ph2(0, lds, true);
        for (int rep = 0; rep < REP_SCP; ++rep) ph3_scpool(l);
        GBAR();
        for (int rep = 0; rep < REP_P4; ++rep) ph4(l, lds);
        GBAR();
        ph_res(l, 0, lds);
        GBAR();
        for (int rep = 0; rep < REP_NORM; ++rep) ph_norm(l, 1, l == 0);
        conv_ffn(l, lds, gridDim.x);
        if (l == 0) conv_mixer(1, lds, gridDim.x);
        GBAR();
        for (int rep = 0; rep < REP_P7; ++rep) ph7(l, lds);
        GBAR();
        ph7b(l);
        GBAR();
        ph_res(l, 1, lds);
        GBAR();
        if (l == 0) { ph_norm(1, 0, true); GBAR(); }
        else ph_final();
    }
#undef GBAR
}

extern "C" void kernel_launch(void* const* d_in, const int* in_sizes, int n_in, void* d_out, int out_size, void* d_ws, size_t ws_size, hipStream_t stream) {
    static int grid_blocks = 0;
    if (grid_blocks == 0) {
        if (n_in != 22 || ws_size < WS_END) { fprintf(stderr, "kernel_launch: unexpected inputs (n_in %d, ws %zu)\n", n_in, ws_size); grid_blocks = -1; return; }
        int dev = 0, cus = 0, per_cu = 0;
        (void)hipGetDevice(&dev);
        (void)hipDeviceGetAttribute(&cus, hipDeviceAttributeMultiprocessorCount, dev);
        if (hipFuncSetAttribute((const void*)mega, hipFuncAttributeMaxDynamicSharedMemorySize, LDS_BYTES) != hipSuccess) { fprintf(stderr, "kernel_launch: hipFuncSetAttribute failed\n"); }
        if (hipOccupancyMaxActiveBlocksPerMultiprocessor(&per_cu, (const void*)mega, 512, LDS_BYTES) != hipSuccess || per_cu < 1) { fprintf(stderr, "kernel_launch: occupancy query gave %d\n", per_cu); per_cu = 1; }
        (void)hipGetLastError();
        grid_blocks = cus * 1;
        fprintf(stderr, "kernel_launch: cus %d per_cu %d grid %d ws %zu\n", cus, per_cu, grid_blocks, ws_size);
    }
    if (grid_blocks < 0) return;
    (void)hipMemsetAsync((char*)d_ws + WS_CTL, 0, WS_MODS + MODS_BYTES, stream);
    Params p{};
    for (int i = 0; i < 22; ++i) p.in[i] = (const float*)d_in[i];
    p.out = (float*)d_out; p.ws = (unsigned char*)d_ws;
    void* args[] = {&p};
    hipError_t e = hipLaunchCooperativeKernel((void*)mega, dim3(grid_blocks), dim3(512), args, LDS_BYTES, stream);
    if (e != hipSuccess) fprintf(stderr, "cooperative launch failed: %s (grid %d)\n", hipGetErrorString(e), grid_blocks);
}
```

Measured before the change: 2.332 ms.

## Batch rows in norm/pool phases, prefetch epilogue reads, use fast rcp/exp intrinsics

Several unrelated micro-optimizations across the megakernel. The norm and final-norm phases now handle four rows per wave, and the short-conv/pooling phase handles two rows per wave with the loaded halo rows shared between them. A residual epilogue issues all of its partial-sum loads before doing any math, and the FFN activation store is widened to 8 bytes. Sigmoid and the reciprocals switch to rcp/exp2 intrinsics, and the GEMM recomputes its staging offsets on every tile iteration, probably to ease register pressure. The trade-off is higher register use and slightly lower precision in sigmoid and the reciprocals.

```diff
diff --git a/kernel.hip b/kernel.hip
--- a/kernel.hip
+++ b/kernel.hip
@@ -76,7 +76,7 @@
     return v;
 }
 DI int tid_() { int t; asm volatile("v_mov_b32 %0, %1" : "=v"(t) : "v"((int)threadIdx.x)); return t; }
-DI float sigmoidf_(float v) { return 1.0f / (1.0f + __expf(-v)); }
+DI float sigmoidf_(float v) { return __builtin_amdgcn_rcpf(1.0f + __builtin_amdgcn_exp2f(v * -1.4426950408889634f)); }
 
 struct Params { const float* in[22]; float* out; unsigned char* ws; };
 typedef const __attribute__((address_space(4))) Params* KP;
@@ -144,7 +144,7 @@
     const size_t hstepA = (size_t)HALF * g.lda * 2, hstepB = (size_t)HALF * g.ldb * 2;
     const size_t tstepA = 2 * hstepA, tstepB = 2 * hstepB;
     const unsigned ldsw = (unsigned)wid * 1024u;
-    const int aoff = lds_byte(wr * 64 + fr, fq * 8), boff = lds_byte(wc * 32 + fr, fq * 8);
+    int aoff = lds_byte(wr * 64 + fr, fq * 8), boff = lds_byte(wc * 32 + fr, fq * 8);
 #define PG8_SA(b, h) (((b) * 2 + (h)) * HTB)
 #define PG8_SB(b, h) ((4 + (b) * 2 + (h)) * HTB)
 #define PG8_STAGE(bufoff, gbase, voff) do { _Pragma("unroll") for (int _i = 0; _i < 2; ++_i) \
@@ -170,6 +170,14 @@
     PG8_STAGE(PG8_SB(1, 0), cB + kstep, voffB); PG8_STAGE(PG8_SA(1, 0), cA + kstep, voffA); PG8_STAGE(PG8_SB(1, 1), cB + hstepB + kstep, voffB);
     PG8_WAIT_V(6); PG8_BAR;
     for (;;) {
+        {
+            int t2; asm volatile("v_mov_b32 %0, %1" : "=v"(t2) : "v"(tid));
+#pragma unroll
+            for (int i = 0; i < 2; ++i) { int R, C; stage_rc(t2 * 16 + i * 8192, R, C); const int Rb = Epi::PERM ? ((R & ~31) + perm32(R & 31)) : R;
+                voffA[i] = (unsigned)(R * g.lda + C) * 2u; voffB[i] = (unsigned)(Rb * g.ldb + C) * 2u; }
+            const int l3 = t2 & 63;
+            aoff = lds_byte(wr * 64 + (l3 & 15), (l3 >> 4) * 8); boff = lds_byte(wc * 32 + (l3 & 15), (l3 >> 4) * 8);
+        }
         const bool has_next = S.next(ui + 1, nxt);
         const char* nA = has_next ? (const char*)g.A + (size_t)nxt.pm * tstepA + (size_t)nxt.koff * 2 : cA;
         const char* nB = has_next ? (const char*)g.Bt + (size_t)nxt.pn * tstepB + (size_t)nxt.koff * 2 : cB;
@@ -345,11 +353,14 @@
         const unsigned yo = (unsigned)(fr * 1024 + 8 * fq);
 #pragma unroll
         for (int ai = 0; ai < 2; ++ai) {
-            u32x2 gw[4][2];
+            u32x2 gw[4][2]; u32x4 pv[4][2];
 #pragma unroll
             for (int m = 0; m < 4; ++m)
 #pragma unroll
-                for (int bj = 0; bj < 2; ++bj) gw[m][bj] = *(const u32x2*)(ub + ((ai * 128 + m * 16) * 4096 + bj * 128) + lo);
+                for (int bj = 0; bj < 2; ++bj) {
+                    gw[m][bj] = *(const u32x2*)(ub + ((ai * 128 + m * 16) * 4096 + bj * 128) + lo);
+                    if (u.tag != 0) pv[m][bj] = *(const u32x4*)(pyb + (size_t)(((ai * 4 + m) * 2 + bj) * 512) * 16);
+                }
 #pragma unroll
             for (int m = 0; m < 4; ++m)
 #pragma unroll
@@ -361,9 +372,9 @@
                         for (int x = 0; x < 4; ++x) { const float gq = ((float)((w >> (8 * x)) & 255u) + 0.5f) * (1.0f / 256.0f); v[n][x] = acc[ai][bj][m][n][x] * gq; } }
                     unsigned char* pp = pyb + (size_t)(((ai * 4 + m) * 2 + bj) * 512) * 16;
                     if (u.tag != 0) {
-                        const u32x4 pv = *(const u32x4*)pp;
-                        v[0][0] += bflo(pv.x); v[0][1] += bfhi(pv.x); v[0][2] += bflo(pv.y); v[0][3] += bfhi(pv.y);
-                        v[1][0] += bflo(pv.z); v[1][1] += bfhi(pv.z); v[1][2] += bflo(pv.w); v[1][3] += bfhi(pv.w);
+                        const u32x4 p4 = pv[m][bj];
+                        v[0][0] += bflo(p4.x); v[0][1] += bfhi(p4.x); v[0][2] += bflo(p4.y); v[0][3] += bfhi(p4.y);
+                        v[1][0] += bflo(p4.z); v[1][1] += bfhi(p4.z); v[1][2] += bflo(p4.w); v[1][3] += bfhi(p4.w);
                     }
                     u32x4 w; w.x = cvtpk(v[0][0], v[0][1]); w.y = cvtpk(v[0][2], v[0][3]); w.z = cvtpk(v[1][0], v[1][1]); w.w = cvtpk(v[1][2], v[1][3]);
                     if (u.tag != 3) *(u32x4*)pp = w;
@@ -446,9 +457,9 @@
             }
 #pragma unroll
             for (int n = 0; n < 2; ++n) {
+                float act[4][4];
 #pragma unroll
                 for (int xp = 0; xp < 2; ++xp) {
-                    float act[4][2];
 #pragma unroll
                     for (int xx = 0; xx < 2; ++xx) {
                         const int x = 2 * xp + xx;
@@ -471,15 +482,17 @@
                             }
                         }
 #pragma unroll
-                        for (int m = 0; m < 4; ++m) act[m][xx] = ca[m] * sigmoidf_(ca[m]) * cb[m];
-                    }
-#pragma unroll
-                    for (int m = 0; m < 4; ++m) {
-                        const bool skip = (m == 0 && fr == 0) || (m == 3 && fr == 15);
-                        if (!skip) *(unsigned*)(ab + ((ai * 128 + m * 16) * DFF + 4 * n + 2 * xp) + alo) = cvtpk(act[m][0], act[m][1]);
+                        for (int m = 0; m < 4; ++m) act[m][x] = ca[m] * sigmoidf_(ca[m]) * cb[m];
                     }
                     asm volatile("" ::: "memory");
                 }
+#pragma unroll
+                for (int m = 0; m < 4; ++m) {
+                    const bool skip = (m == 0 && fr == 0) || (m == 3 && fr == 15);
+                    if (!skip) { u32x2 w; w.x = cvtpk(act[m][0], act[m][1]); w.y = cvtpk(act[m][2], act[m][3]);
+                        *(u32x2*)(ab + ((ai * 128 + m * 16) * DFF + 4 * n) + alo) = w; }
+                }
+                asm volatile("" ::: "memory");
             }
         }
     }
@@ -562,45 +575,53 @@
     }
 }
 
-DI void norm_rows2(const float* x0, const float* x1, const float* gain, const float* md0, const float* md1, int si, bf16_t* o0, bf16_t* o1, int lane, const float* part, float* wb) {
-    const f32x4* xr0 = (const f32x4*)x0 + lane; const f32x4* xr1 = (const f32x4*)x1 + lane;
-    f32x4 v0[4], v1[4]; float s0 = 0.f, s1 = 0.f;
-#pragma unroll
-    for (int j = 0; j < 4; ++j) { v0[j] = xr0[64 * j]; v1[j] = xr1[64 * j]; }
+template <int NR>
+DI void norm_rowsN(const float* x, const float* gain, const float* md, int si, bf16_t* o, int lane, const float* part, float* wb) {
+    f32x4 v[NR][4];
+#pragma unroll
+    for (int i = 0; i < NR; ++i)
+#pragma unroll
+        for (int j = 0; j < 4; ++j) v[i][j] = ((const f32x4*)(x + (size_t)i * D))[lane + 64 * j];
     if (part) {
 #pragma unroll
-        for (int pi = 0; pi < 3; ++pi) { const f32x4* p0 = (const f32x4*)(part + (size_t)pi * MC * D) + lane;
-#pragma unroll
-            for (int j = 0; j < 4; ++j) { v0[j] += p0[64 * j]; v1[j] += p0[256 + 64 * j]; } }
-        f32x4* w0 = (f32x4*)wb + lane;
-#pragma unroll
-        for (int j = 0; j < 4; ++j) { w0[64 * j] = v0[j]; w0[256 + 64 * j] = v1[j]; }
-    }
-#pragma unroll
-    for (int j = 0; j < 4; ++j) { s0 += (v0[j][0] * v0[j][0] + v0[j][1] * v0[j][1]) + (v0[j][2] * v0[j][2] + v0[j][3] * v0[j][3]); s1 += (v1[j][0] * v1[j][0] + v1[j][1] * v1[j][1]) + (v1[j][2] * v1[j][2] + v1[j][3] * v1[j][3]); }
-    const float r0 = rsqrtf(wave_sum(s0) * (1.0f / D) + EPS), r1 = rsqrtf(wave_sum(s1) * (1.0f / D) + EPS);
+        for (int pi = 0; pi < 3; ++pi)
+#pragma unroll
+            for (int i = 0; i < NR; ++i)
+#pragma unroll
+                for (int j = 0; j < 4; ++j) v[i][j] += ((const f32x4*)(part + (size_t)pi * MC * D + (size_t)i * D))[lane + 64 * j];
+#pragma unroll
+        for (int i = 0; i < NR; ++i)
+#pragma unroll
+            for (int j = 0; j < 4; ++j) ((f32x4*)(wb + (size_t)i * D))[lane + 64 * j] = v[i][j];
+    }
+    float rs[NR];
+#pragma unroll
+    for (int i = 0; i < NR; ++i) { float t = 0.f;
+#pragma unroll
+        for (int j = 0; j < 4; ++j) t += (v[i][j][0] * v[i][j][0] + v[i][j][1] * v[i][j][1]) + (v[i][j][2] * v[i][j][2] + v[i][j][3] * v[i][j][3]);
+        rs[i] = rsqrtf(wave_sum(t) * (1.0f / D) + EPS); }
 #pragma unroll
     for (int j = 0; j < 4; ++j) {
         const int c = 256 * j + 4 * lane;
-        const f32x4 g = *(const f32x4*)(gain + c);
-        const f32x4 sh0 = *(const f32x4*)(md0 + si * 1024 + c), sc0 = *(const f32x4*)(md0 + (si + 1) * 1024 + c);
-        const f32x4 sh1 = *(const f32x4*)(md1 + si * 1024 + c), sc1 = *(const f32x4*)(md1 + (si + 1) * 1024 + c);
-        const f32x4 h0 = ((v0[j] * r0) * g) * (1.0f + sc0) + sh0, h1 = ((v1[j] * r1) * g) * (1.0f + sc1) + sh1;
-        u32x2 w0; w0.x = cvtpk(h0[0], h0[1]); w0.y = cvtpk(h0[2], h0[3]);
-        u32x2 w1; w1.x = cvtpk(h1[0], h1[1]); w1.y = cvtpk(h1[2], h1[3]);
-        *(u32x2*)(o0 + c) = w0; *(u32x2*)(o1 + c) = w1;
+        const f32x4 g = *(const f32x4*)(gain + c), sh = *(const f32x4*)(md + si * 1024 + c), sc = *(const f32x4*)(md + (si + 1) * 1024 + c);
+#pragma unroll
+        for (int i = 0; i < NR; ++i) {
+            const f32x4 h = ((v[i][j] * rs[i]) * g) * (1.0f + sc) + sh;
+            u32x2 w; w.x = cvtpk(h[0], h[1]); w.y = cvtpk(h[2], h[3]);
+            *(u32x2*)(o + (size_t)i * D + c) = w;
+        }
     }
 }
 DI void norm_phase(const float* srcL, const float* srcC, bool do_ctx, const float* gain, const float* mods, int si, bf16_t* H, int G, const float* cxp, float* cxw) {
     const int tid = tid_(), lane = tid & 63, wave = tid >> 6;
     const int gw = blockIdx.x * 8 + wave, NGW = G * 8;
     const int nrows = do_ctx ? MT : ML;
-    for (int r = 2 * gw; r < nrows; r += 2 * NGW) {
-        const float *x0, *x1, *md0, *md1;
-        if (r < ML) { x0 = srcL + (size_t)r * D; md0 = mods + (size_t)(r >> 11) * 6144; x1 = x0 + D; md1 = md0; }
-        else { x0 = srcC + (size_t)(r - ML) * D; md0 = mods + (size_t)8 * 6144; x1 = x0 + D; md1 = md0; }
+    for (int r = 4 * gw; r < nrows; r += 4 * NGW) {
+        const float *x0, *md0;
+        if (r < ML) { x0 = srcL + (size_t)r * D; md0 = mods + (size_t)(r >> 11) * 6144; }
+        else { x0 = srcC + (size_t)(r - ML) * D; md0 = mods + (size_t)8 * 6144; }
         const bool pc = (r >= ML) && cxp;
-        norm_rows2(x0, x1, gain, md0, md1, si, H + (size_t)r * D, H + (size_t)(r + 1) * D, lane, pc ? cxp + (size_t)(r - ML) * D : nullptr, pc ? cxw + (size_t)(r - ML) * D : nullptr);
+        norm_rowsN<4>(x0, gain, md0, si, H + (size_t)r * D, lane, pc ? cxp + (size_t)(r - ML) * D : nullptr, pc ? cxw + (size_t)(r - ML) * D : nullptr);
     }
 }
 
@@ -711,7 +732,7 @@
         }
     }
     const float lt = l_run + __shfl_xor(l_run, 32);
-    const float inv = 1.0f / lt;
+    const float inv = __builtin_amdgcn_rcpf(lt);
     bf16_t* orow = ACT4 + (size_t)qrow * 1280 + head * 64;
 #pragma unroll
     for (int g4 = 0; g4 < 4; ++g4) {
@@ -722,51 +743,63 @@
     }
 }
 
+DI void bf8_to_f(const u32x4 v, float (&f)[8]) { f[0] = bflo(v.x); f[1] = bfhi(v.x); f[2] = bflo(v.y); f[3] = bfhi(v.y); f[4] = bflo(v.z); f[5] = bfhi(v.z); f[6] = bflo(v.w); f[7] = bfhi(v.w); }
 DI void scpool_phase(const bf16_t* ZS, const bf16_t* ZP, bf16_t* ACT4, const float* convw, int nrows, int G) {
     const int tid = tid_(), lane = tid & 63, wave = tid >> 6;
-    int gw = blockIdx.x * 8 + wave, NGW = G * 8;
-    for (int r = gw; r < nrows; r += NGW) {
+    const int gw = blockIdx.x * 8 + wave, NGW = G * 8;
+    for (int r = 2 * gw; r < nrows; r += 2 * NGW) {
         int t, N; if (r < ML) { t = r & 2047; N = SEQ; } else { t = (r - ML) & 255; N = CTXL; }
         if (lane < 32) {
             const int c = lane * 8;
-            float a[8];
-#pragma unroll
-            for (int j = 0; j < 8; ++j) a[j] = 0.f;
-#pragma unroll
-            for (int dt = -1; dt <= 1; ++dt) {
-                if (t + dt >= 0 && t + dt < N) {
-                    const bf16_t* row = ZS + (size_t)(r + dt) * 768;
-                    const u32x4 gc = *(const u32x4*)(row + 256 + c), xs = *(const u32x4*)(row + 512 + c);
-                    const f32x4 w0 = *(const f32x4*)(convw + (dt + 1) * 256 + c), w1 = *(const f32x4*)(convw + (dt + 1) * 256 + c + 4);
-                    a[0] += w0[0] * bflo(gc.x) * bflo(xs.x); a[1] += w0[1] * bfhi(gc.x) * bfhi(xs.x);
-                    a[2] += w0[2] * bflo(gc.y) * bflo(xs.y); a[3] += w0[3] * bfhi(gc.y) * bfhi(xs.y);
-                    a[4] += w1[0] * bflo(gc.z) * bflo(xs.z); a[5] += w1[1] * bfhi(gc.z) * bfhi(xs.z);
-                    a[6] += w1[2] * bflo(gc.w) * bflo(xs.w); a[7] += w1[3] * bfhi(gc.w) * bfhi(xs.w);
-                }
+            u32x4 gcv[4], xsv[4];
+#pragma unroll
+            for (int i = 0; i < 4; ++i) {
+                int dt = i - 1; const bool ok = (t + dt >= 0) && (t + dt < N); if (!ok) dt = 0;
+                const bf16_t* row = ZS + (size_t)(r + dt) * 768;
+                gcv[i] = *(const u32x4*)(row + 256 + c); xsv[i] = *(const u32x4*)(row + 512 + c);
             }
-            const u32x4 gb = *(const u32x4*)(ZS + (size_t)r * 768 + c);
-            u32x4 w; w.x = cvtpk(bflo(gb.x) * a[0], bfhi(gb.x) * a[1]); w.y = cvtpk(bflo(gb.y) * a[2], bfhi(gb.y) * a[3]);
-            w.z = cvtpk(bflo(gb.z) * a[4], bfhi(gb.z) * a[5]); w.w = cvtpk(bflo(gb.w) * a[6], bfhi(gb.w) * a[7]);
-            *(u32x4*)(ACT4 + (size_t)r * 1280 + 512 + c) = w;
+            const u32x4 gb0 = *(const u32x4*)(ZS + (size_t)r * 768 + c), gb1 = *(const u32x4*)(ZS + (size_t)(r + 1) * 768 + c);
+            float w[3][8];
+#pragma unroll
+            for (int k = 0; k < 3; ++k) { const f32x4 a = *(const f32x4*)(convw + k * 256 + c), b2 = *(const f32x4*)(convw + k * 256 + c + 4);
+#pragma unroll
+                for (int x = 0; x < 4; ++x) { w[k][x] = a[x]; w[k][4 + x] = b2[x]; } }
+            float pr[4][8];
+#pragma unroll
+            for (int i = 0; i < 4; ++i) { float g8[8], x8[8]; bf8_to_f(gcv[i], g8); bf8_to_f(xsv[i], x8); const bool ok = (t + i - 1 >= 0) && (t + i - 1 < N);
+#pragma unroll
+                for (int j = 0; j < 8; ++j) pr[i][j] = ok ? g8[j] * x8[j] : 0.f; }
+            float b0[8], b1[8]; bf8_to_f(gb0, b0); bf8_to_f(gb1, b1);
+            float o0[8], o1[8];
+#pragma unroll
+            for (int j = 0; j < 8; ++j) { o0[j] = b0[j] * (w[0][j] * pr[0][j] + w[1][j] * pr[1][j] + w[2][j] * pr[2][j]); o1[j] = b1[j] * (w[0][j] * pr[1][j] + w[1][j] * pr[2][j] + w[2][j] * pr[3][j]); }
+            u32x4 w0; w0.x = cvtpk(o0[0], o0[1]); w0.y = cvtpk(o0[2], o0[3]); w0.z = cvtpk(o0[4], o0[5]); w0.w = cvtpk(o0[6], o0[7]);
+            u32x4 w1; w1.x = cvtpk(o1[0], o1[1]); w1.y = cvtpk(o1[2], o1[3]); w1.z = cvtpk(o1[4], o1[5]); w1.w = cvtpk(o1[6], o1[7]);
+            *(u32x4*)(ACT4 + (size_t)r * 1280 + 512 + c) = w0; *(u32x4*)(ACT4 + (size_t)(r + 1) * 1280 + 512 + c) = w1;
         } else {
             const int c = (lane - 32) * 8, gi = c >> 6, wdw = 2 << gi, left = (wdw - 1) >> 1, right = wdw >> 1;
-            const int lo = (t - left) > 0 ? (t - left) : 0, hi = (t + right + 1) < N ? (t + right + 1) : N;
-            float a[8];
-#pragma unroll
-            for (int j = 0; j < 8; ++j) a[j] = 0.f;
-            u32x4 pv[16];
-#pragma unroll
-            for (int i = 0; i < 16; ++i) { int tt = lo + i; tt = tt < hi ? tt : (hi - 1); pv[i] = *(const u32x4*)(ZP + (size_t)(r - t + tt) * 256 + c); }
-#pragma unroll
-            for (int i = 0; i < 16; ++i) if (lo + i < hi) {
-                const u32x4 v = pv[i];
-                a[0] += bflo(v.x); a[1] += bfhi(v.x); a[2] += bflo(v.y); a[3] += bfhi(v.y); a[4] += bflo(v.z); a[5] += bfhi(v.z); a[6] += bflo(v.w); a[7] += bfhi(v.w);
+            u32x4 pv[17];
+#pragma unroll
+            for (int i = 0; i < 17; ++i) { int tt = t - left + i; tt = tt < 0 ? 0 : (tt > N - 1 ? N - 1 : tt); pv[i] = *(const u32x4*)(ZP + (size_t)(r - t + tt) * 256 + c); }
+            const u32x4 x0v = *(const u32x4*)(ZP + (size_t)r * 256 + c), x1v = *(const u32x4*)(ZP + (size_t)(r + 1) * 256 + c);
+            float a0[8], a1[8];
+#pragma unroll
+            for (int j = 0; j < 8; ++j) { a0[j] = 0.f; a1[j] = 0.f; }
+#pragma unroll
+            for (int i = 0; i < 17; ++i) {
+                const int tt = t - left + i; const bool ok = (tt >= 0) && (tt < N);
+                float f[8]; bf8_to_f(pv[i], f);
+                const bool in0 = ok && (i < wdw), in1 = ok && (i >= 1) && (i <= wdw);
+#pragma unroll
+                for (int j = 0; j < 8; ++j) { a0[j] += in0 ? f[j] : 0.f; a1[j] += in1 ? f[j] : 0.f; }
             }
-            const float ic = 1.0f / (float)(hi - lo);
-            const u32x4 x = *(const u32x4*)(ZP + (size_t)r * 256 + c);
-            u32x4 w; w.x = cvtpk(a[0] * ic - bflo(x.x), a[1] * ic - bfhi(x.x)); w.y = cvtpk(a[2] * ic - bflo(x.y), a[3] * ic - bfhi(x.y));
-            w.z = cvtpk(a[4] * ic - bflo(x.z), a[5] * ic - bfhi(x.z)); w.w = cvtpk(a[6] * ic - bflo(x.w), a[7] * ic - bfhi(x.w));
-            *(u32x4*)(ACT4 + (size_t)r * 1280 + 1024 + c) = w;
+            const int lo0 = (t - left) > 0 ? (t - left) : 0, hi0 = (t + right + 1) < N ? (t + right + 1) : N;
+            const int lo1 = (t + 1 - left) > 0 ? (t + 1 - left) : 0, hi1 = (t + right + 2) < N ? (t + right + 2) : N;
+            const float ic0 = __builtin_amdgcn_rcpf((float)(hi0 - lo0)), ic1 = __builtin_amdgcn_rcpf((float)(hi1 - lo1));
+            float x0[8], x1[8]; bf8_to_f(x0v, x0); bf8_to_f(x1v, x1);
+            u32x4 w0; w0.x = cvtpk(a0[0] * ic0 - x0[0], a0[1] * ic0 - x0[1]); w0.y = cvtpk(a0[2] * ic0 - x0[2], a0[3] * ic0 - x0[3]); w0.z = cvtpk(a0[4] * ic0 - x0[4], a0[5] * ic0 - x0[5]); w0.w = cvtpk(a0[6] * ic0 - x0[6], a0[7] * ic0 - x0[7]);
+            u32x4 w1; w1.x = cvtpk(a1[0] * ic1 - x1[0], a1[1] * ic1 - x1[1]); w1.y = cvtpk(a1[2] * ic1 - x1[2], a1[3] * ic1 - x1[3]); w1.z = cvtpk(a1[4] * ic1 - x1[4], a1[5] * ic1 - x1[5]); w1.w = cvtpk(a1[6] * ic1 - x1[6], a1[7] * ic1 - x1[7]);
+            *(u32x4*)(ACT4 + (size_t)r * 1280 + 1024 + c) = w0; *(u32x4*)(ACT4 + (size_t)(r + 1) * 1280 + 1024 + c) = w1;
         }
     }
 }
@@ -858,7 +891,7 @@
     for (int it = cu; it < 192; it += G) {
         const int l = it / 96, rem = it % 96, kc = rem / 12, cb = rem % 12;
         __syncthreads();
-        for (int e = tid; e < 9 * 128; e += 512) { const int v = e >> 7, k = kc * 128 + (e & 127); const float cv = (v < 8) ? cvec[v * D + k] : cctx[k]; sm[e] = cv / (1.0f + __expf(-cv)); }
+        for (int e = tid; e < 9 * 128; e += 512) { const int v = e >> 7, k = kc * 128 + (e & 127); const float cv = (v < 8) ? cvec[v * D + k] : cctx[k]; sm[e] = cv * sigmoidf_(cv); }
         __syncthreads();
         const int j = cb * 512 + tid;
         float a[9];
@@ -1003,14 +1036,22 @@
     KP q = getp();
     const int tid = tid_(), lane = tid & 63, gw = blockIdx.x * 8 + (tid >> 6), NGW = gridDim.x * 8;
     const float* fg = q->in[21]; float* OUT = q->out;
-    for (int r = gw; r < ML; r += NGW) {
-        f32x4* xr = (f32x4*)(OUT + (size_t)r * D) + lane;
-        f32x4 v[4]; float s = 0.f;
-#pragma unroll
-        for (int j = 0; j < 4; ++j) { v[j] = xr[64 * j]; s += (v[j][0] * v[j][0] + v[j][1] * v[j][1]) + (v[j][2] * v[j][2] + v[j][3] * v[j][3]); }
-        const float rstd = rsqrtf(wave_sum(s) * (1.0f / D) + EPS);
-#pragma unroll
-        for (int j = 0; j < 4; ++j) { const f32x4 gg = *(const f32x4*)(fg + 256 * j + 4 * lane); xr[64 * j] = (v[j] * rstd) * gg; }
+    for (int r = 4 * gw; r < ML; r += 4 * NGW) {
+        f32x4 v[4][4];
+#pragma unroll
+        for (int i = 0; i < 4; ++i)
+#pragma unroll
+            for (int j = 0; j < 4; ++j) v[i][j] = ((const f32x4*)(OUT + (size_t)(r + i) * D))[lane + 64 * j];
+        float rs[4];
+#pragma unroll
+        for (int i = 0; i < 4; ++i) { float t = 0.f;
+#pragma unroll
+            for (int j = 0; j < 4; ++j) t += (v[i][j][0] * v[i][j][0] + v[i][j][1] * v[i][j][1]) + (v[i][j][2] * v[i][j][2] + v[i][j][3] * v[i][j][3]);
+            rs[i] = rsqrtf(wave_sum(t) * (1.0f / D) + EPS); }
+#pragma unroll
+        for (int j = 0; j < 4; ++j) { const f32x4 gg = *(const f32x4*)(fg + 256 * j + 4 * lane);
+#pragma unroll
+            for (int i = 0; i < 4; ++i) ((f32x4*)(OUT + (size_t)(r + i) * D))[lane + 64 * j] = (v[i][j] * rs[i]) * gg; }
     }
 }
 
```

Result: faster. 2.224 ms (-4.6%).
